# Kernel optimization log

Measured on AMD Instinct MI355X. Metric: run time of the kernel, lower is better.

Reference implementation:

```python
"""Hybrid streaming encoder trunk, one inference step for two request groups sharing the same weights.

Per layer (sandwich RMSNorm on each sub-layer):
  h = RMSNorm(x); z = h @ W_in (one combined projection, columns split into
      [pool u | hgrn q | hgrn f | hgrn i | hgrn g])
  mixer A (512 ch, 4 channel groups): trailing-window mean over 2/4/8/16 frames minus the
      frame itself (cumulative-sum form), per-group linear map, per-channel scale
  mixer B (512 ch, 4 heads x 128): HGRN2 recurrence with lower-bounded forget gate and state
      expansion, per-token exact, evaluated chunkwise (64-frame chunks), per-head RMSNorm,
      SiLU output gate
  x += RMSNorm(concat(A, B) @ W_out)
  x += RMSNorm(SwiGLU(RMSNorm(x)))

Inputs:
  x_prompt   (BATCH, SEQ, D_MODEL)         first frames of new streams (positions 0..SEQ-1)
  x_sample   (DEC_BATCH, DEC_SEQ, D_MODEL) next frames of running streams (positions PAST_LEN..)
  cache_pool (DEPTH, DEC_BATCH, 15, 512)   last 15 pooling-input rows of each running stream
  state_hgrn (DEPTH, DEC_BATCH, 4, 128, 128) HGRN2 matrix state of each running stream
  weights (leading DEPTH axis; lb_logits has DEPTH+1 rows)
Outputs (tuple):
  y_prompt          (BATCH, SEQ, D_MODEL)
  y_sample          (DEC_BATCH, DEC_SEQ, D_MODEL)
  new_pool_prompt   (DEPTH, BATCH, 15, 512)
  new_hgrn_prompt   (DEPTH, BATCH, 4, 128, 128)
  new_pool_sample   (DEPTH, DEC_BATCH, 15, 512)
  new_hgrn_sample   (DEPTH, DEC_BATCH, 4, 128, 128)
"""
import jax, jax.numpy as jnp
from jax import lax

D_MODEL = 1024
BATCH = 8
SEQ = 8192
DEPTH = 1
DEC_BATCH = 16
DEC_SEQ = 32

CHUNK = 64
D_MIX = D_MODEL
D_POOL = D_MIX // 2
D_HG = D_MIX - D_POOL
POOL_WINDOWS = (2, 4, 8, 16)
N_POOL_GROUPS = len(POOL_WINDOWS)
POOL_GROUP = D_POOL // N_POOL_GROUPS
POOL_HIST = max(POOL_WINDOWS) - 1
HG_HEAD_DIM = 128
HG_HEADS = D_HG // HG_HEAD_DIM
D_IN = D_POOL + 4 * D_HG
D_FF = -(-8 * D_MODEL // (3 * 256)) * 256
EPS = 1e-6


def rmsnorm(x, g):
    xf = x.astype(jnp.float32)
    y = xf * lax.rsqrt(jnp.mean(xf * xf, axis=-1, keepdims=True) + EPS)
    return (y * g.astype(jnp.float32)).astype(x.dtype)


def pool_mix(u_ext, n_valid, w_pool, pool_scale):
    B = u_ext.shape[0]
    L = u_ext.shape[1] - POOL_HIST
    uf = u_ext.astype(jnp.float32)
    csum = jnp.concatenate([jnp.zeros_like(uf[:, :1]), jnp.cumsum(uf, axis=1)], axis=1)
    u_cur = uf[:, POOL_HIST:]
    t = jnp.arange(L, dtype=jnp.float32)
    outs = []
    for g, w in enumerate(POOL_WINDOWS):
        sl = slice(g * POOL_GROUP, (g + 1) * POOL_GROUP)
        hi = csum[:, POOL_HIST + 1:, sl]
        lo = csum[:, POOL_HIST + 1 - w:POOL_HIST + 1 - w + L, sl]
        count = jnp.minimum(t + 1.0 + n_valid, float(w))
        outs.append((hi - lo) / count[None, :, None] - u_cur[:, :, sl])
    d = jnp.stack(outs, axis=2)
    y = jnp.einsum('blgc,gcd->blgd', d, w_pool.astype(jnp.float32)).reshape(B, L, D_POOL)
    return (y * pool_scale.astype(jnp.float32)).astype(u_ext.dtype)


def hgrn_chunk(S0, q, k, v, logf):
    C = q.shape[2]
    b = jnp.cumsum(logf, axis=2)
    causal = jnp.tril(jnp.ones((C, C), dtype=bool))
    diff = b[:, :, :, None, :] - b[:, :, None, :, :]
    decay = jnp.exp(jnp.where(causal[None, None, :, :, None], diff, -jnp.inf))
    attn = jnp.einsum('bhtk,bhsk,bhtsk->bhts', q, k, decay)
    o = jnp.einsum('bhts,bhsv->bhtv', attn, v) + jnp.einsum('bhtk,bhkv->bhtv', q * jnp.exp(b), S0)
    b_last = b[:, :, -1:, :]
    k_dec = k * jnp.exp(b_last - b)
    S1 = jnp.exp(b_last[:, :, 0, :])[..., None] * S0 + jnp.einsum('bhsk,bhsv->bhkv', k_dec, v)
    return S1, o


def hgrn_run(S0, q, k, v, logf):
    B, H, L, K = q.shape
    if L <= CHUNK:
        return hgrn_chunk(S0, q, k, v, logf)
    n = L // CHUNK

    def to_chunks(a):
        return a.reshape(B, H, n, CHUNK, a.shape[-1]).transpose(2, 0, 1, 3, 4)

    def step(S, xs):
        return hgrn_chunk(S, *xs)

    S_fin, o = lax.scan(step, S0, (to_chunks(q), to_chunks(k), to_chunks(v), to_chunks(logf)))
    o = o.transpose(1, 2, 0, 3, 4).reshape(B, H, L, -1)
    return S_fin, o


def to_heads(a):
    B, L, _ = a.shape
    return a.reshape(B, L, HG_HEADS, HG_HEAD_DIM).transpose(0, 2, 1, 3)


def layer(x, pool_hist, n_valid, S0, g_pre_mix, w_in, w_pool, pool_scale, lb, g_hg_norm,
          w_out, g_post_mix, g_pre_ffn, w_gate, w_up, w_down, g_post_ffn):
    B, L, _ = x.shape
    h = rmsnorm(x, g_pre_mix)
    z = h @ w_in
    u, zq, zf, zi, zg = jnp.split(z, [D_POOL, D_POOL + D_HG, D_POOL + 2 * D_HG, D_POOL + 3 * D_HG], axis=-1)
    u_ext = jnp.concatenate([pool_hist.astype(u.dtype), u], axis=1)
    y_pool = pool_mix(u_ext, n_valid, w_pool, pool_scale)
    new_pool = u_ext[:, -POOL_HIST:]
    lbf = lb.astype(jnp.float32)
    zff = zf.astype(jnp.float32)
    q = jax.nn.silu(zq.astype(jnp.float32))
    fgate = lbf + (1.0 - lbf) * jax.nn.sigmoid(zff)
    kin = (1.0 - lbf) * jax.nn.sigmoid(-zff)
    logf = jnp.log(fgate)
    S1, o = hgrn_run(S0.astype(jnp.float32), to_heads(q), to_heads(kin),
                     to_heads(zi.astype(jnp.float32)), to_heads(logf))
    o = rmsnorm(o.transpose(0, 2, 1, 3), g_hg_norm).reshape(B, L, D_HG)
    y_hg = (o * jax.nn.silu(zg.astype(jnp.float32))).astype(x.dtype)
    y_mix = jnp.concatenate([y_pool.astype(x.dtype), y_hg], axis=-1) @ w_out
    x = x + rmsnorm(y_mix, g_post_mix)
    h2 = rmsnorm(x, g_pre_ffn)
    f = (jax.nn.silu(h2 @ w_gate) * (h2 @ w_up)) @ w_down
    x = x + rmsnorm(f, g_post_ffn)
    return x, new_pool, S1


def setup_inputs(seed: int = 0) -> dict:
    key = jax.random.key(seed)
    ks = jax.random.split(key, 20)
    f32 = jnp.float32

    def nrm(k, shape, scale):
        return jax.random.normal(k, shape, f32) * scale

    return {
        "x_prompt": nrm(ks[0], (BATCH, SEQ, D_MODEL), 1.0),
        "x_sample": nrm(ks[1], (DEC_BATCH, DEC_SEQ, D_MODEL), 1.0),
        "cache_pool": nrm(ks[2], (DEPTH, DEC_BATCH, POOL_HIST, D_POOL), 1.0),
        "state_hgrn": nrm(ks[3], (DEPTH, DEC_BATCH, HG_HEADS, HG_HEAD_DIM, HG_HEAD_DIM), 0.5),
        "g_pre_mix": 1.0 + nrm(ks[4], (DEPTH, D_MODEL), 0.05),
        "w_in": nrm(ks[5], (DEPTH, D_MODEL, D_IN), D_MODEL ** -0.5),
        "w_pool": nrm(ks[6], (DEPTH, N_POOL_GROUPS, POOL_GROUP, POOL_GROUP), POOL_GROUP ** -0.5),
        "pool_scale": 1.0 + nrm(ks[7], (DEPTH, D_POOL), 0.05),
        "lb_logits": nrm(ks[8], (DEPTH + 1, D_HG), 0.5),
        "g_hg_norm": 1.0 + nrm(ks[9], (DEPTH, HG_HEAD_DIM), 0.05),
        "w_out": nrm(ks[10], (DEPTH, D_MIX, D_MODEL), D_MIX ** -0.5),
        "g_post_mix": 1.0 + nrm(ks[11], (DEPTH, D_MODEL), 0.05),
        "g_pre_ffn": 1.0 + nrm(ks[12], (DEPTH, D_MODEL), 0.05),
        "w_gate": nrm(ks[13], (DEPTH, D_MODEL, D_FF), D_MODEL ** -0.5),
        "w_up": nrm(ks[14], (DEPTH, D_MODEL, D_FF), D_MODEL ** -0.5),
        "w_down": nrm(ks[15], (DEPTH, D_FF, D_MODEL), D_FF ** -0.5),
        "g_post_ffn": 1.0 + nrm(ks[16], (DEPTH, D_MODEL), 0.05),
    }


def reference(x_prompt, x_sample, cache_pool, state_hgrn, g_pre_mix, w_in, w_pool, pool_scale,
              lb_logits, g_hg_norm, w_out, g_post_mix, g_pre_ffn, w_gate, w_up, w_down, g_post_ffn):
    lb_all = jnp.cumsum(jax.nn.softmax(lb_logits.astype(jnp.float32), axis=0), axis=0)
    xp = x_prompt
    xs = x_sample
    pools_p, hgrn_p, pools_s, hgrn_s = [], [], [], []
    for l in range(DEPTH):
        ws = (g_pre_mix[l], w_in[l], w_pool[l], pool_scale[l], lb_all[l], g_hg_norm[l], w_out[l],
              g_post_mix[l], g_pre_ffn[l], w_gate[l], w_up[l], w_down[l], g_post_ffn[l])
        hist0 = jnp.zeros((xp.shape[0], POOL_HIST, D_POOL), xp.dtype)
        S0 = jnp.zeros((xp.shape[0], HG_HEADS, HG_HEAD_DIM, HG_HEAD_DIM), jnp.float32)
        xp, np_p, S_p = layer(xp, hist0, 0, S0, *ws)
        xs, np_s, S_s = layer(xs, cache_pool[l], POOL_HIST, state_hgrn[l], *ws)
        pools_p.append(np_p)
        hgrn_p.append(S_p)
        pools_s.append(np_s)
        hgrn_s.append(S_s)
    new_pool_prompt = jnp.stack(pools_p, axis=0)
    new_hgrn_prompt = jnp.stack(hgrn_p, axis=0)
    new_pool_sample = jnp.stack(pools_s, axis=0)
    new_hgrn_sample = jnp.stack(hgrn_s, axis=0)
    return (xp, xs, new_pool_prompt, new_hgrn_prompt, new_pool_sample, new_hgrn_sample)
```

## Files before the change

### kernel.hip

```cpp
#include <hip/hip_runtime.h>
#include <hip/hip_cooperative_groups.h>
#include <cstdio>
#include <cstdint>
namespace cg = cooperative_groups;

#define LAS __attribute__((address_space(3)))
typedef unsigned short bf16_t;
typedef short bf16x8 __attribute__((ext_vector_type(8)));
typedef short bf16x4 __attribute__((ext_vector_type(4)));
typedef float f32x4 __attribute__((ext_vector_type(4)));
typedef float f32x2 __attribute__((ext_vector_type(2)));
typedef unsigned u32x4 __attribute__((ext_vector_type(4)));
typedef unsigned u32x2 __attribute__((ext_vector_type(2)));
typedef _Float16 f16x2 __attribute__((ext_vector_type(2)));

constexpr int DM = 1024, MP = 65536, MS = 512, MT = MP + MS;
constexpr int SEQ = 8192, DSEQ = 32, NBP = 8, NBS = 16;
constexpr int DPOOL = 512, DHG = 512, DIN = 2560, DFF = 2816, NGU = 2 * DFF;
constexpr float EPS = 1e-6f;
constexpr float LOG2E = 1.4426950408889634f, LN2 = 0.6931471805599453f;
constexpr size_t OFF_Y = 0, OFF_PP = (size_t)MT * DM, OFF_HP = OFF_PP + 8 * 15 * 512, OFF_PS = OFF_HP + 8 * 4 * 16384, OFF_HS = OFF_PS + 16 * 15 * 512;
constexpr size_t MiB = 1u << 20;
constexpr size_t WS_CTL = 0, CTL_ZERO_BYTES = 65536;
constexpr size_t WS_WIN = 2 * MiB;
constexpr size_t WS_WOUT = 8 * MiB;
constexpr size_t WS_WGU = 10 * MiB;
constexpr size_t WS_WD = 22 * MiB;
constexpr size_t WS_WP = 28 * MiB;
constexpr size_t WS_LB = 29 * MiB;
constexpr size_t WS_LD = 30 * MiB;
constexpr size_t WS_SLOC = 32 * MiB;
constexpr int TROWS = MP / 2 + MS;
__host__ __device__ constexpr int nsp_of(int team) { return team == 0 ? 2 : 0; }
__host__ __device__ constexpr int trows_of(int team) { return MP / 2 + 256 * nsp_of(team); }
constexpr size_t WS_TEAM = 64 * MiB, TEAM_BYTES = 480 * MiB;
constexpr size_t T_A = 0;
constexpr size_t T_C = 65 * MiB;
constexpr size_t T_SS = 130 * MiB;
constexpr size_t T_RS0 = T_SS + (size_t)(2.25 * 1048576);
constexpr size_t T_RS2 = T_SS + (size_t)(2.50 * 1048576);
constexpr size_t T_B = 133 * MiB;
constexpr size_t PART_B = (size_t)TROWS * 512 * 2;
constexpr size_t T_U = T_B, T_Q = T_B + PART_B, T_KIN = T_B + 2 * PART_B, T_V = T_B + 3 * PART_B, T_SG = T_B + 4 * PART_B, T_LOGF = T_B + 5 * PART_B;
constexpr size_t T_ACT = T_B;
constexpr size_t T_END = T_LOGF + (size_t)TROWS * 512 * 2;
constexpr size_t T_X1 = 328 * MiB;
constexpr size_t T_SLAB = 393 * MiB;
constexpr size_t T_XB = 405 * MiB;
constexpr size_t T_SLAB5 = T_XB;
constexpr size_t WS_END = WS_TEAM + 2 * TEAM_BYTES;
static_assert(T_END <= T_X1 && T_X1 + (size_t)TROWS * 2048 <= T_SLAB && T_SLAB + (size_t)2 * 4 * 256 * 1024 * 4 <= T_XB && T_XB + (size_t)TROWS * 2048 <= TEAM_BYTES && T_ACT + (size_t)TROWS * DFF * 2 <= T_END &&
              (size_t)2 * 11 * 256 * 1024 * 4 <= (size_t)TROWS * 2048 &&
              WS_END <= 1024 * MiB && T_A + (size_t)TROWS * 2048 <= T_C && T_C + (size_t)TROWS * 2048 <= T_SS && T_SS + (size_t)TROWS * 64 <= T_RS0 && T_RS2 + (size_t)TROWS * 4 <= T_B, "ws map");

__device__ __forceinline__ unsigned cvt_pk_bf16(float lo, float hi) { unsigned r; asm volatile("v_cvt_pk_bf16_f32 %0, %1, %2" : "=v"(r) : "v"(lo), "v"(hi)); return r; }
__device__ __forceinline__ unsigned pk_f16(float lo, float hi) { const f16x2 h = (f16x2){(_Float16)lo, (_Float16)hi}; return __builtin_bit_cast(unsigned, h); }
__device__ __forceinline__ f32x2 unpk_f16(unsigned u) { const f16x2 h = __builtin_bit_cast(f16x2, u); return (f32x2){(float)h.x, (float)h.y}; }
__device__ __forceinline__ float bf_lo(unsigned u) { return __builtin_bit_cast(float, u << 16); }
__device__ __forceinline__ float bf_hi(unsigned u) { return __builtin_bit_cast(float, u & 0xffff0000u); }
__device__ __forceinline__ float fexp2(float x) { return __builtin_amdgcn_exp2f(x); }
__device__ __forceinline__ float flog2(float x) { return __builtin_amdgcn_logf(x); }
__device__ __forceinline__ float frcp(float x) { return __builtin_amdgcn_rcpf(x); }
__device__ __forceinline__ float fsigmoid(float x) { return frcp(1.0f + fexp2(-LOG2E * x)); }
__device__ __forceinline__ float fsilu(float x) { return x * fsigmoid(x); }
__device__ __forceinline__ float wave_sum(float v) {
#pragma unroll
    for (int o = 1; o < 64; o <<= 1) v += __shfl_xor(v, o);
    return v;
}

namespace pg8 {
#define PG8_LAS __attribute__((address_space(3)))
constexpr int BM = 256, BK = 64, HALF = 128, HTB = HALF * BK * 2, STAGE_BYTES = 8 * HTB, NXT = 4  , WGM = 8;
constexpr int NPP = 256  , TPP = 128  ;
__host__ __device__ __forceinline__ int lds_byte(int r, int c) { const int st = (r >> 4) * 2 + (c >> 5), rr = r & 15, cc = c & 31, ob = rr * 64 + cc * 2; return st * 1024 + (ob ^ (((ob >> 9) & 1) << 5)); }
__host__ __device__ __forceinline__ void stage_rc(int b, int& R, int& C) { const int st = b / 1024, sb = b % 1024, swz = sb ^ (((sb >> 9) & 1) << 5); R = (st >> 1) * 16 + swz / 64; C = (st & 1) * 32 + (swz % 64) / 2; }
__host__ __device__ __forceinline__ int perm32(int rho) { const int n = rho >> 4, i = rho & 15; return 8 * (i >> 2) + 4 * n + (i & 3); }
struct Unit { int pm, pn, kt0, nkt, slab; };
struct Gemm { const bf16_t* A; const bf16_t* Bt; int M, N, K; };
struct StaticOrder {
    int nM, nN, nwg, G, c, nsl, nkt, nsp;
    __host__ __device__ void init(int nM_, int N, int K, int G_, int c_, int nsl_, int nsp_ = 0) { nM = nM_; nN = N / BM; nwg = nM * nN; G = G_; c = c_; nsl = nsl_; nkt = K / BK; nsp = nsp_; }
    __host__ __device__ bool next(int i, Unit& u) const {
        const long L = (long)i * G + c;
        if (L >= nwg) { int s = (int)(L - nwg); if (s >= nsp * nsl * nN) return false;
            const int sp = s / (nsl * nN); s -= sp * nsl * nN;
            u.pm = 128 + sp; u.pn = s % nN; u.kt0 = 4 * (s / nN); u.nkt = 4; u.slab = 1 + sp * nsl + s / nN; return true; }
        int wgid = (int)L; { const int q = nwg / NXT, r = nwg % NXT, xcd = wgid % NXT, off = wgid / NXT; wgid = (xcd < r ? xcd * (q + 1) : r * (q + 1) + (xcd - r) * q) + off; }
        const int nig = WGM * nN, gid = wgid / nig, fm = gid * WGM, gsz = (nM - fm) < WGM ? (nM - fm) : WGM;
        u.pm = fm + ((wgid % nig) % gsz);
        u.pn = (wgid % nig) / gsz; u.kt0 = 0; u.nkt = nkt; u.slab = 0; return true;
    }
    __device__ __forceinline__ void a_ready(const Unit&) const {}
    __device__ __forceinline__ void done(const Unit&) const {}
};

constexpr int EPI_STG_OFF = 131072 + 256, EPI_STG_WAVE = 16 * 144;
__device__ __forceinline__ void store_lines16(PG8_LAS unsigned char* T, const u32x4& w0, const u32x4& w1, bf16_t* dst, size_t pitch, int fr, int fq) {
    *(PG8_LAS u32x4*)(T + fr * 144 + 16 * fq) = w0; *(PG8_LAS u32x4*)(T + fr * 144 + 64 + 16 * fq) = w1;
    asm volatile("" ::: "memory");
    const int l = fq * 16 + fr, rr = l >> 3, ch = l & 7;
    const u32x4 a = *(const PG8_LAS u32x4*)(T + rr * 144 + 16 * ch), b = *(const PG8_LAS u32x4*)(T + (rr + 8) * 144 + 16 * ch);
    asm volatile("" ::: "memory");
    *(u32x4*)(dst + (size_t)rr * pitch + 8 * ch) = a; *(u32x4*)(dst + (size_t)(rr + 8) * pitch + 8 * ch) = b;
}

struct EpiZ {
    static constexpr bool PERM = true, AFTER_DRAIN = false;
    unsigned char* tws; const float* LB; PG8_LAS unsigned char* stg;
    __device__ __forceinline__ void operator()(const f32x4 (&acc)[2][2][4][2], const Unit& u, int wr, int wc, int fr, int fq) const {
        bf16_t* const U = (bf16_t*)(tws + T_U); bf16_t* const Q = (bf16_t*)(tws + T_Q); bf16_t* const V = (bf16_t*)(tws + T_V); bf16_t* const SG = (bf16_t*)(tws + T_SG);
        bf16_t* const LOGF = (bf16_t*)(tws + T_LOGF);
        PG8_LAS unsigned char* T = stg + (wr * 4 + wc) * EPI_STG_WAVE;
        const int rowg = u.pm * BM + wr * 64;
        const int type = u.pn >> 1;
        const int colw = (u.pn & 1) * 256 + wc * 64;
        if (type == 2) {
            f32x4 lbv[2][2];
#pragma unroll
            for (int bj = 0; bj < 2; ++bj) { lbv[bj][0] = *(const f32x4*)(LB + colw + bj * 32 + 8 * fq); lbv[bj][1] = *(const f32x4*)(LB + colw + bj * 32 + 8 * fq + 4); }
#pragma unroll
            for (int ai = 0; ai < 2; ++ai)
#pragma unroll
                for (int m = 0; m < 4; ++m) { const size_t ro = (size_t)(rowg + ai * HALF + m * 16) * 512 + colw;
                    u32x4 lw[2];
#pragma unroll
                    for (int bj = 0; bj < 2; ++bj) { f32x4 lf[2];
#pragma unroll
                        for (int n = 0; n < 2; ++n)
#pragma unroll
                            for (int e = 0; e < 4; ++e) { const float z = acc[ai][bj][m][n][e], lb = lbv[bj][n][e], s = fsigmoid(z), oml = 1.0f - lb;
                                lf[n][e] = flog2(lb + oml * s); }
                        lw[bj].x = pk_f16(lf[0][0], lf[0][1]); lw[bj].y = pk_f16(lf[0][2], lf[0][3]); lw[bj].z = pk_f16(lf[1][0], lf[1][1]); lw[bj].w = pk_f16(lf[1][2], lf[1][3]); }
                    store_lines16(T, lw[0], lw[1], LOGF + ro, 512, fr, fq);
                    asm volatile("" ::: "memory"); }
        } else {
            bf16_t* O = type == 0 ? U : (type == 1 ? Q : (type == 3 ? V : SG));
            const bool act = (type == 1) || (type == 4);
#pragma unroll
            for (int ai = 0; ai < 2; ++ai)
#pragma unroll
                for (int m = 0; m < 4; ++m) { const size_t ro = (size_t)(rowg + ai * HALF + m * 16) * 512 + colw;
                    u32x4 w[2];
#pragma unroll
                    for (int bj = 0; bj < 2; ++bj) { f32x4 v0 = acc[ai][bj][m][0], v1 = acc[ai][bj][m][1];
                        if (act) {
#pragma unroll
                            for (int e = 0; e < 4; ++e) { v0[e] = fsilu(v0[e]); v1[e] = fsilu(v1[e]); } }
                        w[bj].x = cvt_pk_bf16(v0[0], v0[1]); w[bj].y = cvt_pk_bf16(v0[2], v0[3]); w[bj].z = cvt_pk_bf16(v1[0], v1[1]); w[bj].w = cvt_pk_bf16(v1[2], v1[3]); }
                    store_lines16(T, w[0], w[1], O + ro, 512, fr, fq);
                    asm volatile("" ::: "memory"); }
        }
    }
};
struct EpiAct {
    static constexpr bool PERM = true, AFTER_DRAIN = false;
    bf16_t* ACT;
    __device__ __forceinline__ void operator()(const f32x4 (&acc)[2][2][4][2], const Unit& u, int wr, int wc, int fr, int fq) const {
        const int kt = u.pn * 2 + (wc >> 1);
        const int ob = fr * 64 + fq * 16, inb = ob ^ (((ob >> 9) & 1) << 5);
#pragma unroll
        for (int ai = 0; ai < 2; ++ai)
#pragma unroll
            for (int m = 0; m < 4; ++m) {
                unsigned char* p = (unsigned char*)ACT + ((size_t)(u.pm * 2 + ai) * (DFF / 64) + kt) * 16384 + ((wr * 4 + m) * 2 + (wc & 1)) * 1024 + inb;
                f32x4 a0, a1;
#pragma unroll
                for (int e = 0; e < 4; ++e) {
                    a0[e] = (acc[ai][0][m][0][e] * acc[ai][1][m][0][e]) * frcp(1.0f + fexp2(acc[ai][0][m][0][e]));
                    a1[e] = (acc[ai][0][m][1][e] * acc[ai][1][m][1][e]) * frcp(1.0f + fexp2(acc[ai][0][m][1][e])); }
                u32x4 w; w.x = cvt_pk_bf16(a0[0], a0[1]); w.y = cvt_pk_bf16(a0[2], a0[3]); w.z = cvt_pk_bf16(a1[0], a1[1]); w.w = cvt_pk_bf16(a1[2], a1[3]);
                *(u32x4*)p = w; }
    }
};
struct EpiRow {
    static constexpr bool PERM = true, AFTER_DRAIN = false;
    bf16_t* O; float* SS; float* SLAB; PG8_LAS unsigned char* stg;
    __device__ __forceinline__ void operator()(const f32x4 (&acc)[2][2][4][2], const Unit& u, int wr, int wc, int fr, int fq) const {
        if (u.slab) {
            float* base = SLAB + (size_t)(u.slab - 1) * 256 * DM + u.pn * BM + wc * 64 + 8 * fq;
#pragma unroll
            for (int ai = 0; ai < 2; ++ai)
#pragma unroll
                for (int m = 0; m < 4; ++m) { float* p = base + (size_t)(wr * 64 + fr + ai * HALF + m * 16) * DM;
#pragma unroll
                    for (int bj = 0; bj < 2; ++bj) { *(f32x4*)(p + bj * 32) = acc[ai][bj][m][0]; *(f32x4*)(p + bj * 32 + 4) = acc[ai][bj][m][1]; }
                    asm volatile("" ::: "memory"); }
            return;
        }
        PG8_LAS unsigned char* T = stg + (wr * 4 + wc) * EPI_STG_WAVE;
        const int rowg = u.pm * BM + wr * 64, colw = u.pn * BM + wc * 64;
#pragma unroll
        for (int ai = 0; ai < 2; ++ai)
#pragma unroll
            for (int m = 0; m < 4; ++m) { const int row = rowg + ai * HALF + m * 16; float s = 0.f; u32x4 w[2];
#pragma unroll
                for (int bj = 0; bj < 2; ++bj) { const f32x4 v0 = acc[ai][bj][m][0], v1 = acc[ai][bj][m][1];
                    s += (v0[0] * v0[0] + v0[1] * v0[1]) + (v0[2] * v0[2] + v0[3] * v0[3]) + (v1[0] * v1[0] + v1[1] * v1[1]) + (v1[2] * v1[2] + v1[3] * v1[3]);
                    w[bj].x = cvt_pk_bf16(v0[0], v0[1]); w[bj].y = cvt_pk_bf16(v0[2], v0[3]); w[bj].z = cvt_pk_bf16(v1[0], v1[1]); w[bj].w = cvt_pk_bf16(v1[2], v1[3]); }
                store_lines16(T, w[0], w[1], O + (size_t)row * DM + colw, DM, fr, fq);
                s += __shfl_xor(s, 16); s += __shfl_xor(s, 32);
                if (fq == 0) SS[(size_t)(row >> 4) * 256 + (u.pn * 4 + wc) * 16 + fr] = s; }
    }
};

template <class Epi, class Sched, bool ALIGN_EPI = false, bool SP2 = false, bool ATILED = false>
__device__ __forceinline__ void gemm_phase(PG8_LAS unsigned char* lds, const Gemm g, const Sched& S, const Epi& E) {
    int tid = threadIdx.x; asm volatile("" : "+v"(tid));
    const int wid = __builtin_amdgcn_readfirstlane(tid >> 6), lane = tid & 63, wr = wid >> 2, wc = wid & 3, fr = lane & 15, fq = lane >> 4;
    const int K = g.K;
    unsigned voffA[2], voffB[2];
#pragma unroll
    for (int i = 0; i < 2; ++i) { int R, C; stage_rc(tid * 16 + i * 8192, R, C);
        voffA[i] = ATILED ? (unsigned)(tid * 16 + i * 8192) : (unsigned)(R * K + C) * 2u; voffB[i] = (unsigned)(tid * 16 + i * 8192); }
    const size_t kstep = ATILED ? (size_t)16384 : (size_t)(BK * 2);
    const size_t hstep = ATILED ? (size_t)(K / BK) * 16384 : (size_t)HALF * K * 2;
    const size_t kstepB = 16384, qstep = (size_t)(K / BK) * 16384, tstepB = 2 * qstep;
    const size_t tstep = 2 * hstep;
    const unsigned ldsw = (unsigned)wid * 1024u;
    const int aoff = lds_byte(wr * 64 + fr, fq * 8), boff = lds_byte(wc * 32 + fr, fq * 8);
#define PG8_SA(b, h) (((b) * 2 + (h)) * HTB)
#define PG8_SB(b, h) ((4 + (b) * 2 + (h)) * HTB)
#define PG8_STAGE(bufoff, gbase, voff) do { _Pragma("unroll") for (int _i = 0; _i < 2; ++_i) \
        __builtin_amdgcn_global_load_lds((const unsigned*)((const char*)(gbase) + (voff)[_i]), (PG8_LAS unsigned*)(lds + (bufoff) + ldsw + _i * 8192), 16, 0, 0); } while (0)
#define PG8_LDA(dst, b, h) do { _Pragma("unroll") for (int m = 0; m < 4; ++m) _Pragma("unroll") for (int k = 0; k < 2; ++k) dst[m][k] = *(const PG8_LAS bf16x8*)(lds + PG8_SA(b, h) + aoff + m * 2048 + k * 1024); } while (0)
#define PG8_LDB(dst, b, h) do { _Pragma("unroll") for (int n = 0; n < 2; ++n) _Pragma("unroll") for (int k = 0; k < 2; ++k) dst[n][k] = *(const PG8_LAS bf16x8*)(lds + PG8_SB(b, h) + boff + n * 2048 + k * 1024); } while (0)
#define PG8_MMA(ai, bj, At, Bt) do { __builtin_amdgcn_s_setprio(1); _Pragma("unroll") for (int m = 0; m < 4; ++m) _Pragma("unroll") for (int n = 0; n < 2; ++n) _Pragma("unroll") for (int k = 0; k < 2; ++k) \
        acc[ai][bj][m][n] = __builtin_amdgcn_mfma_f32_16x16x32_bf16(Bt[n][k], At[m][k], acc[ai][bj][m][n], 0, 0, 0); __builtin_amdgcn_s_setprio(0); } while (0)
#define PG8_WAIT_V(n) asm volatile("s_waitcnt vmcnt(" #n ")" ::: "memory")
#define PG8_WAIT_L(n) asm volatile("s_waitcnt lgkmcnt(" #n ")" ::: "memory")
#define PG8_BAR __builtin_amdgcn_s_barrier()
#define PG8_SCHED __builtin_amdgcn_sched_barrier(0)
    Unit cur, nxt; int ui = 0;
    if (!S.next(0, cur)) return;
    f32x4 acc[2][2][4][2];
#pragma unroll
    for (int a = 0; a < 2; ++a)
#pragma unroll
        for (int b = 0; b < 2; ++b)
#pragma unroll
            for (int m = 0; m < 4; ++m)
#pragma unroll
                for (int n = 0; n < 2; ++n) acc[a][b][m][n] = (f32x4){0.f, 0.f, 0.f, 0.f};
    bf16x8 At[4][2], B0[2][2], B1[2][2];
    const char* cA = (const char*)g.A + (size_t)cur.pm * tstep + (size_t)cur.kt0 * kstep; const char* cB = (const char*)g.Bt + (size_t)cur.pn * tstepB + (size_t)cur.kt0 * kstepB;
    S.a_ready(cur);
    if constexpr (SP2) {
        PG8_STAGE(PG8_SB(0, 0), cB, voffB); PG8_STAGE(PG8_SB(0, 1), cB + qstep, voffB); PG8_STAGE(PG8_SA(0, 0), cA, voffA); PG8_STAGE(PG8_SA(0, 1), cA + hstep, voffA);
        if (wr == 1) PG8_BAR;
        PG8_WAIT_V(2); PG8_BAR;
        PG8_STAGE(PG8_SB(1, 0), cB + kstepB, voffB); PG8_STAGE(PG8_SA(1, 0), cA + kstep, voffA); PG8_STAGE(PG8_SB(1, 1), cB + qstep + kstepB, voffB);
        PG8_WAIT_V(6); PG8_BAR;
    } else {
        PG8_STAGE(PG8_SB(0, 0), cB, voffB); PG8_STAGE(PG8_SA(0, 0), cA, voffA); PG8_STAGE(PG8_SB(0, 1), cB + qstep, voffB); PG8_STAGE(PG8_SA(0, 1), cA + hstep, voffA);
        if (wr == 1) PG8_BAR;
        PG8_WAIT_V(4); PG8_BAR;
        PG8_STAGE(PG8_SB(1, 0), cB + kstepB, voffB); PG8_STAGE(PG8_SA(1, 0), cA + kstep, voffA); PG8_STAGE(PG8_SB(1, 1), cB + qstep + kstepB, voffB);
        PG8_WAIT_V(6); PG8_BAR;
    }
    for (;;) {
        const bool has_next = S.next(ui + 1, nxt);
        const char* nA = has_next ? (const char*)g.A + (size_t)nxt.pm * tstep + (size_t)nxt.kt0 * kstep : cA; const char* nB = has_next ? (const char*)g.Bt + (size_t)nxt.pn * tstepB + (size_t)nxt.kt0 * kstepB : cB;
        const int nt = cur.nkt;
        for (int t = 0; t < nt; t += 2) {
            const bool last = (t == nt - 2);
            const char* a1 = cA + (size_t)(t + 1) * kstep;
            const char* a2 = last ? nA : cA + (size_t)(t + 2) * kstep; const char* b2 = last ? nB : cB + (size_t)(t + 2) * kstepB;
            const char* a3 = a2 + kstep; const char* b3 = b2 + kstepB;
            if (last && has_next) S.a_ready(nxt);
            if constexpr (SP2) {
            PG8_LDB(B0, 0, 0); PG8_LDB(B1, 0, 1); PG8_SCHED; PG8_LDA(At, 0, 0); PG8_STAGE(PG8_SA(1, 1), a1 + hstep, voffA);
            PG8_WAIT_V(8); PG8_WAIT_L(0); PG8_BAR; PG8_MMA(0, 0, At, B0); PG8_MMA(0, 1, At, B1); PG8_BAR; PG8_SCHED;
            PG8_LDA(At, 0, 1); PG8_STAGE(PG8_SB(0, 0), b2, voffB); PG8_STAGE(PG8_SB(0, 1), b2 + qstep, voffB); PG8_STAGE(PG8_SA(0, 0), a2, voffA);
            PG8_WAIT_V(8); PG8_WAIT_L(0); PG8_BAR; PG8_MMA(1, 0, At, B0); PG8_MMA(1, 1, At, B1); PG8_BAR; PG8_SCHED;
            PG8_LDB(B0, 1, 0); PG8_LDB(B1, 1, 1); PG8_SCHED; PG8_LDA(At, 1, 0); PG8_STAGE(PG8_SA(0, 1), a2 + hstep, voffA);
            PG8_WAIT_V(8); PG8_WAIT_L(0); PG8_BAR; PG8_MMA(0, 0, At, B0); PG8_MMA(0, 1, At, B1); PG8_BAR; PG8_SCHED;
            PG8_LDA(At, 1, 1); PG8_STAGE(PG8_SB(1, 0), b3, voffB); PG8_STAGE(PG8_SB(1, 1), b3 + qstep, voffB); PG8_STAGE(PG8_SA(1, 0), a3, voffA);
            PG8_WAIT_V(8); PG8_WAIT_L(0); PG8_BAR; PG8_MMA(1, 0, At, B0); PG8_MMA(1, 1, At, B1); PG8_BAR; PG8_SCHED;
            } else {
            PG8_LDB(B0, 0, 0); PG8_SCHED; PG8_LDA(At, 0, 0); PG8_STAGE(PG8_SA(1, 1), a1 + hstep, voffA);
            PG8_WAIT_L(8); PG8_BAR; PG8_WAIT_L(0); PG8_MMA(0, 0, At, B0); PG8_BAR; PG8_SCHED;
            PG8_LDB(B1, 0, 1); PG8_STAGE(PG8_SB(0, 0), b2, voffB);
            PG8_BAR; PG8_WAIT_L(0); PG8_MMA(0, 1, At, B1); PG8_BAR;
            PG8_LDA(At, 0, 1); PG8_STAGE(PG8_SA(0, 0), a2, voffA);
            PG8_BAR; PG8_WAIT_L(0); PG8_MMA(1, 0, At, B0); PG8_BAR; PG8_SCHED;
            PG8_STAGE(PG8_SB(0, 1), b2 + qstep, voffB);
            PG8_WAIT_V(6); PG8_BAR; PG8_MMA(1, 1, At, B1); PG8_BAR;
            PG8_LDB(B0, 1, 0); PG8_SCHED; PG8_LDA(At, 1, 0); PG8_STAGE(PG8_SA(0, 1), a2 + hstep, voffA);
            PG8_WAIT_L(8); PG8_BAR; PG8_WAIT_L(0); PG8_MMA(0, 0, At, B0); PG8_BAR; PG8_SCHED;
            PG8_LDB(B1, 1, 1); PG8_STAGE(PG8_SB(1, 0), b3, voffB);
            PG8_BAR; PG8_WAIT_L(0); PG8_MMA(0, 1, At, B1); PG8_BAR;
            PG8_LDA(At, 1, 1); PG8_STAGE(PG8_SA(1, 0), a3, voffA);
            PG8_BAR; PG8_WAIT_L(0); PG8_MMA(1, 0, At, B0); PG8_BAR; PG8_SCHED;
            PG8_STAGE(PG8_SB(1, 1), b3 + qstep, voffB);
            PG8_WAIT_V(6); PG8_BAR; PG8_MMA(1, 1, At, B1); PG8_BAR;
            }
        }
        if constexpr (ALIGN_EPI) { if (wr == 0) PG8_BAR; }
        if constexpr (!Epi::AFTER_DRAIN) { E(acc, cur, wr, wc, fr, fq); S.done(cur); }
        if (!has_next) break;
#pragma unroll
        for (int a = 0; a < 2; ++a)
#pragma unroll
            for (int b = 0; b < 2; ++b)
#pragma unroll
                for (int m = 0; m < 4; ++m)
#pragma unroll
                    for (int n = 0; n < 2; ++n) acc[a][b][m][n] = (f32x4){0.f, 0.f, 0.f, 0.f};
        cur = nxt; cA = nA; cB = nB; ++ui;
        if constexpr (ALIGN_EPI) { if (wr == 1) PG8_BAR; }
    }
    PG8_WAIT_V(0);
    if constexpr (!ALIGN_EPI) { if (wr == 0) PG8_BAR; }
    PG8_BAR;
#undef PG8_SA
#undef PG8_SB
#undef PG8_STAGE
#undef PG8_LDA
#undef PG8_LDB
#undef PG8_MMA
#undef PG8_WAIT_V
#undef PG8_WAIT_L
#undef PG8_BAR
#undef PG8_SCHED
}
}

struct Args {
    const float* in[17];
    float* out; unsigned char* ws;
};
static_assert(sizeof(Args) == 19 * 8, "no padding");
typedef const __attribute__((address_space(4))) Args* ArgP;
__device__ __forceinline__ ArgP get_args() { ArgP p = (ArgP)__builtin_amdgcn_kernarg_segment_ptr(); asm volatile("" : "+s"(p)); return p; }
__device__ __forceinline__ int opaque_tid() { int t = threadIdx.x; asm volatile("" : "+v"(t)); return t; }
enum { I_XP = 0, I_XS, I_CACHE, I_STATE, I_GPRE, I_WIN, I_WPOOL, I_PSCALE, I_LBL, I_GHG, I_WOUT, I_GPOST, I_GPFFN, I_WG, I_WU, I_WD, I_GPOSTF };

constexpr int LDS_BYTES = 151552;

template <int MODE>
__device__ __forceinline__ void transpose_item(const float* W, int K, int N, bf16_t* WT, LAS float* scr, int item, int lane, const float* gk = nullptr) {
    const int nblk = N / 32, kb = item / nblk, nb = item % nblk, k0 = 64 * kb, n0 = 32 * nb;
    {
        const int rr = lane >> 3, cc = lane & 7;
        f32x4 v[8];
#pragma unroll
        for (int i = 0; i < 8; ++i) v[i] = *(const f32x4*)(W + (size_t)(k0 + 8 * i + rr) * N + n0 + 4 * cc);
#pragma unroll
        for (int i = 0; i < 8; ++i) { const int kk = 8 * i + rr; const float gs = (gk ? gk[k0 + kk] : 1.0f) * (MODE == 1 ? -LOG2E : (MODE == 2 ? -LN2 : 1.0f));
            scr[kk * 33 + 4 * cc + 0] = v[i].x * gs; scr[kk * 33 + 4 * cc + 1] = v[i].y * gs; scr[kk * 33 + 4 * cc + 2] = v[i].z * gs; scr[kk * 33 + 4 * cc + 3] = v[i].w * gs; }
    }
    asm volatile("s_waitcnt lgkmcnt(0)" ::: "memory");
    const int c = lane & 7;
#pragma unroll
    for (int j = 0; j < 4; ++j) { const int n = (lane >> 3) + 8 * j; const LAS float* s = scr + (8 * c) * 33 + n;
        u32x4 o; o.x = cvt_pk_bf16(s[0 * 33], s[1 * 33]); o.y = cvt_pk_bf16(s[2 * 33], s[3 * 33]); o.z = cvt_pk_bf16(s[4 * 33], s[5 * 33]); o.w = cvt_pk_bf16(s[6 * 33], s[7 * 33]);
        if (MODE == 3) { *(u32x4*)(WT + (size_t)(n0 + n) * K + k0 + 8 * c) = o; }
        else {
            int pn, w, h;
            if (MODE == 0) { pn = n0 >> 8; w = (n0 >> 6) & 3; h = (n0 >> 5) & 1; }
            else { pn = n0 >> 7; w = (n0 >> 5) & 3; h = MODE - 1; }
            const int R = 32 * w + 16 * ((n >> 2) & 1) + ((n >> 3) << 2) + (n & 3);
            unsigned char* img = (unsigned char*)WT + ((size_t)(pn * 2 + h) * (K / 64) + kb) * 16384;
            *(u32x4*)(img + pg8::lds_byte(R, 8 * c)) = o;
        }
    }
    asm volatile("s_waitcnt lgkmcnt(0)" ::: "memory");
}
__device__ __forceinline__ const float* xrow_ptr(const float* xp, const float* xs, int m) { return m < MP ? xp + (size_t)m * DM : xs + (size_t)(m - MP) * DM; }

__device__ __forceinline__ int team_row(int t, int r) { return r < MP / 2 ? t * (MP / 2) + r : MP + (r - MP / 2); }
__device__ __forceinline__ int team_panel(int t, int p) { return p < 128 ? t * 128 + p : 256 + t; }

template <int PART>
__device__ __forceinline__ void p0_weights(ArgP ap, LAS unsigned char* lds, int tid, int wave, int lane, int gw, int NGW) {
    unsigned char* ws = ap->ws;
    LAS float* scr = (LAS float*)(lds + wave * 16384);
    constexpr int I_IN = 16 * 80, I_OUT = 16 * 32, I_G = 16 * 88, I_D = 44 * 32, I_P = 8;
    if (PART == 0) {
        constexpr int NITEMS = I_IN + I_OUT + 4 * I_P;
        for (int it = gw; it < NITEMS; it += NGW) {
            int r = it;
            if (r < I_IN) { transpose_item<0>(ap->in[I_WIN], DM, DIN, (bf16_t*)(ws + WS_WIN), scr, r, lane); continue; } r -= I_IN;
            if (r < I_OUT) { transpose_item<0>(ap->in[I_WOUT], DM, DM, (bf16_t*)(ws + WS_WOUT), scr, r, lane); continue; } r -= I_OUT;
            { const int g = r / I_P; transpose_item<3>(ap->in[I_WPOOL] + g * 16384, 128, 128, (bf16_t*)(ws + WS_WP) + g * 16384, scr, r % I_P, lane); }
        }
        if (blockIdx.x == 0) {
            const float l0 = ap->in[I_LBL][tid], l1 = ap->in[I_LBL][512 + tid];
            ((float*)(ws + WS_LB))[tid] = frcp(1.0f + fexp2((l1 - l0) * LOG2E));
        }
    } else {
        constexpr int NITEMS = 2 * I_G + I_D;
        for (int it = gw; it < NITEMS; it += NGW) {
            int r = it;
            if (r < I_G) { transpose_item<1>(ap->in[I_WG], DM, DFF, (bf16_t*)(ws + WS_WGU), scr, r, lane, ap->in[I_GPFFN]); continue; } r -= I_G;
            if (r < I_G) { transpose_item<2>(ap->in[I_WU], DM, DFF, (bf16_t*)(ws + WS_WGU), scr, r, lane, ap->in[I_GPFFN]); continue; } r -= I_G;
            transpose_item<0>(ap->in[I_WD], DFF, DM, (bf16_t*)(ws + WS_WD), scr, r, lane);
        }
    }
}
constexpr int RW = 4;
static_assert(TROWS % RW == 0 && (MP / 2) % RW == 0, "rows per wave step");
__device__ __forceinline__ void p0_xn(ArgP ap, int t, int gw, int NGW, int lane) {
    unsigned char* tw = ap->ws + WS_TEAM + (size_t)t * TEAM_BYTES;
    bf16_t* XB = (bf16_t*)(tw + T_XB); float* RS0 = (float*)(tw + T_RS0);
    const float* xp = ap->in[I_XP]; const float* xs = ap->in[I_XS];
    f32x4 gv[4];
#pragma unroll
    for (int j = 0; j < 4; ++j) gv[j] = ((const f32x4*)ap->in[I_GPRE] + lane)[64 * j];
    for (int r0 = gw * RW; r0 < trows_of(t); r0 += NGW * RW) {
        f32x4 v[RW][4];
#pragma unroll
        for (int i = 0; i < RW; ++i) { const f32x4* xr = (const f32x4*)xrow_ptr(xp, xs, team_row(t, r0 + i)) + lane;
#pragma unroll
            for (int j = 0; j < 4; ++j) v[i][j] = xr[64 * j]; }
#pragma unroll
        for (int i = 0; i < RW; ++i) { float s = 0.f;
#pragma unroll
            for (int j = 0; j < 4; ++j) s += (v[i][j].x * v[i][j].x + v[i][j].y * v[i][j].y) + (v[i][j].z * v[i][j].z + v[i][j].w * v[i][j].w);
            const float rs = 1.0f / sqrtf(wave_sum(s) * (1.0f / DM) + EPS);
            if (lane == 0) RS0[r0 + i] = rs;
            u32x2* o8 = (u32x2*)(XB + (size_t)(r0 + i) * DM) + lane;
#pragma unroll
            for (int j = 0; j < 4; ++j) { u32x2 w; w.x = cvt_pk_bf16(v[i][j].x * rs * gv[j].x, v[i][j].y * rs * gv[j].y); w.y = cvt_pk_bf16(v[i][j].z * rs * gv[j].z, v[i][j].w * rs * gv[j].w); o8[64 * j] = w; } }
    }
}
__device__ __forceinline__ float sum16(float v) { v += __shfl_xor(v, 1); v += __shfl_xor(v, 2); v += __shfl_xor(v, 4); v += __shfl_xor(v, 8); return v; }

constexpr int H_QT = 0;
constexpr int H_KT = 17408;
constexpr int H_KD = 34816;
constexpr int H_VT = 53248;
constexpr int H_AM = 71680;
constexpr int H_PART = 80896;
constexpr int H_DEC = 84992;
constexpr int H_EBR = 85504;
constexpr int H_SSQ = 86016;
constexpr int H_DECS = 90112;
constexpr int H_GT = 90112 + 7 * 512;
constexpr int H_YT = H_GT + 64 * 272;
constexpr int H_GHG = H_YT + 64 * 272;
constexpr int H_END = H_GHG + 512;
static_assert(H_END <= 131072, "hgrn lds");
#define LDS_BAR() do { asm volatile("s_waitcnt lgkmcnt(0)" ::: "memory"); __builtin_amdgcn_s_barrier(); asm volatile("" ::: "memory"); } while (0)

struct HgrnIO {
    const unsigned* Q; const unsigned* V; const unsigned* SG;
    const unsigned* LOGF;
    bf16_t* YCAT; const float* ghg;
};
enum { HM_LOCAL = 0, HM_SAMPLE = 2, HM_FINAL = 3 };
struct HRaw { unsigned lf[8], qq[8], vv[8]; };
template <int MODE, int NTOK>
__device__ __forceinline__ void hg_load(HRaw& R, const HgrnIO& io, int crow, int h, int wave, int cp) {
    constexpr bool FULL = (MODE == HM_SAMPLE || MODE == HM_FINAL);
    const int hoff = h * 64 + cp;
    if (NTOK == 64 || wave < NTOK / 8) {
#pragma unroll
        for (int j = 0; j < 8; ++j) { const size_t r = (size_t)(crow + 8 * wave + j);
            R.lf[j] = io.LOGF[r * 256 + hoff]; R.vv[j] = io.V[r * 256 + hoff]; R.qq[j] = FULL ? io.Q[r * 256 + hoff] : 0u; }
    } else {
#pragma unroll
        for (int j = 0; j < 8; ++j) { R.lf[j] = 0u; R.vv[j] = 0u; R.qq[j] = 0u; }
    }
}
template <int NTOK>
__device__ __forceinline__ void hg_epi(LAS unsigned char* lds, int par, const f32x4 (&acc)[4], int wave, int fr, int g4) {
    LAS float* SSQ = (LAS float*)(lds + H_SSQ); LAS bf16_t* YT = (LAS bf16_t*)(lds + H_YT); const LAS bf16_t* GT = (const LAS bf16_t*)(lds + H_GT);
    f32x4 a0[4], a1[4]; u32x2 sg[4];
    const f32x4 ghv = *(const LAS f32x4*)(lds + H_GHG + (16 * wave + 4 * g4) * 4);
#pragma unroll
    for (int ti = 0; ti < 4; ++ti) { const int t = 16 * ti + fr;
        a0[ti] = *(const LAS f32x4*)(SSQ + par * 512 + t * 8); a1[ti] = *(const LAS f32x4*)(SSQ + par * 512 + t * 8 + 4);
        sg[ti] = *(const LAS u32x2*)(GT + t * 136 + 16 * wave + 4 * g4); }
    __builtin_amdgcn_sched_barrier(0);
#pragma unroll
    for (int ti = 0; ti < 4; ++ti) { const int t = 16 * ti + fr;
        const float rs = __builtin_amdgcn_rsqf(((a0[ti][0] + a0[ti][1]) + (a0[ti][2] + a0[ti][3]) + (a1[ti][0] + a1[ti][1]) + (a1[ti][2] + a1[ti][3])) * (1.0f / 128.0f) + EPS);
        const float y0 = acc[ti][0] * rs * ghv[0] * bf_lo(sg[ti].x), y1 = acc[ti][1] * rs * ghv[1] * bf_hi(sg[ti].x);
        const float y2 = acc[ti][2] * rs * ghv[2] * bf_lo(sg[ti].y), y3 = acc[ti][3] * rs * ghv[3] * bf_hi(sg[ti].y);
        u32x2 w_; w_.x = cvt_pk_bf16(y0, y1); w_.y = cvt_pk_bf16(y2, y3);
        *(LAS u32x2*)(YT + t * 136 + 16 * wave + 4 * g4) = w_; }
}
template <int NTOK>
__device__ __forceinline__ void hg_flush(LAS unsigned char* lds, const HgrnIO& io, int crow, int h, int wave, int lane) {
    LAS bf16_t* YT = (LAS bf16_t*)(lds + H_YT);
#pragma unroll
    for (int p = 0; p < 2; ++p) { const int t = 8 * wave + 4 * p + (lane >> 4), ch = lane & 15;
        const u32x4 o = *(const LAS u32x4*)(YT + t * 136 + 8 * ch);
        if (NTOK == 64 || t < NTOK) *(u32x4*)(io.YCAT + (size_t)(crow + t) * DM + 512 + h * 128 + 8 * ch) = o; }
}
__device__ __forceinline__ void hg_prefix(LAS unsigned char* lds, const HRaw& R, int wave, int cp) {
    f32x2 t = unpk_f16(R.lf[0]);
#pragma unroll
    for (int j = 1; j < 8; ++j) t += unpk_f16(R.lf[j]);
    *(LAS f32x2*)((LAS float*)(lds + H_PART) + wave * 128 + 2 * cp) = t;
}
template <int MODE>
__device__ __forceinline__ void hg_estage(LAS unsigned char* lds, const HRaw& R, float (&ldacc)[2], int wave, int cp) {
    constexpr bool FULL = (MODE == HM_SAMPLE || MODE == HM_FINAL);
    LAS bf16_t* QT = (LAS bf16_t*)(lds + H_QT); LAS bf16_t* KT = (LAS bf16_t*)(lds + H_KT); LAS bf16_t* KD = (LAS bf16_t*)(lds + H_KD); LAS bf16_t* VT = (LAS bf16_t*)(lds + H_VT);
    LAS float* PART = (LAS float*)(lds + H_PART); LAS float* DEC = (LAS float*)(lds + H_DEC); LAS float* EBR = (LAS float*)(lds + H_EBR);
    f32x2 off = (f32x2){0.f, 0.f}, bref = off, blast = off, own = off;
#pragma unroll
    for (int w2 = 0; w2 < 8; ++w2) { const f32x2 t = *(const LAS f32x2*)(PART + w2 * 128 + 2 * cp); if (w2 < wave) off += t; if (w2 == wave) own = t; if (w2 < 4) bref += t; blast += t; }
    const f32x2 edl = (f32x2){fexp2(blast.x - bref.x), fexp2(blast.y - bref.y)};
    f32x2 fj[8]; float kt0[8], kt1[8];
    f32x2 r = (f32x2){fexp2(bref.x - off.x - own.x), fexp2(bref.y - off.y - own.y)};
#pragma unroll
    for (int j = 7; j >= 0; --j) { const f32x2 lfj = unpk_f16(R.lf[j]); fj[j] = (f32x2){fexp2(lfj.x), fexp2(lfj.y)};
        kt0[j] = (1.0f - fj[j].x) * r.x; kt1[j] = (1.0f - fj[j].y) * r.y;
        r *= fj[j]; }
    unsigned kd0[4], kd1[4], v0[4], v1[4];
    float kdp0 = 0.f, kdp1 = 0.f; unsigned vlo = 0u;
    f32x2 e = (f32x2){fexp2(off.x - bref.x), fexp2(off.y - bref.y)};
#pragma unroll
    for (int j = 0; j < 8; ++j) {
        const float k0 = kt0[j], k1 = kt1[j];
        const int t = 8 * wave + j;
        if (FULL) {
            e *= fj[j];
            *(LAS unsigned*)(QT + t * 136 + 2 * cp) = cvt_pk_bf16(bf_lo(R.qq[j]) * e.x, bf_hi(R.qq[j]) * e.y);
            *(LAS unsigned*)(KT + t * 136 + 2 * cp) = cvt_pk_bf16(k0, k1);
        }
        const float d0 = k0 * edl.x, d1 = k1 * edl.y;
        if (j & 1) { kd0[j >> 1] = cvt_pk_bf16(kdp0, d0); kd1[j >> 1] = cvt_pk_bf16(kdp1, d1); v0[j >> 1] = (vlo & 0xffffu) | (R.vv[j] << 16); v1[j >> 1] = (vlo >> 16) | (R.vv[j] & 0xffff0000u); }
        else { kdp0 = d0; kdp1 = d1; vlo = R.vv[j]; }
    }
    *(LAS u32x4*)(KD + (2 * cp) * 72 + 8 * wave) = (u32x4){kd0[0], kd0[1], kd0[2], kd0[3]};
    *(LAS u32x4*)(KD + (2 * cp + 1) * 72 + 8 * wave) = (u32x4){kd1[0], kd1[1], kd1[2], kd1[3]};
    *(LAS u32x4*)(VT + (2 * cp) * 72 + 8 * wave) = (u32x4){v0[0], v0[1], v0[2], v0[3]};
    *(LAS u32x4*)(VT + (2 * cp + 1) * 72 + 8 * wave) = (u32x4){v1[0], v1[1], v1[2], v1[3]};
    if (wave == 0) { *(LAS f32x2*)(DEC + 2 * cp) = (f32x2){fexp2(blast.x), fexp2(blast.y)}; if (FULL) *(LAS f32x2*)(EBR + 2 * cp) = (f32x2){fexp2(bref.x), fexp2(bref.y)}; ldacc[0] += blast.x; ldacc[1] += blast.y; }
}
template <int MODE>
__device__ __forceinline__ void hg_stepA(LAS unsigned char* lds, f32x4 (&S)[8], f32x4 (&accO)[4], bf16x8 (&vf)[2], int wave, int fr, int g4) {
    constexpr bool FULL = (MODE == HM_SAMPLE || MODE == HM_FINAL);
    LAS bf16_t* QT = (LAS bf16_t*)(lds + H_QT); LAS bf16_t* KT = (LAS bf16_t*)(lds + H_KT); LAS bf16_t* KD = (LAS bf16_t*)(lds + H_KD);
    LAS bf16_t* VT = (LAS bf16_t*)(lds + H_VT); LAS bf16_t* AM = (LAS bf16_t*)(lds + H_AM);
    LAS float* DEC = (LAS float*)(lds + H_DEC); LAS float* EBR = (LAS float*)(lds + H_EBR);
    if (FULL) {
#pragma unroll
        for (int rep = 0; rep < 2; ++rep) {
            const int idx = wave + 8 * rep;
            if (idx < 10) {
                const int ti = idx >= 6 ? 3 : (idx >= 3 ? 2 : (idx >= 1 ? 1 : 0)), sj = idx - ti * (ti + 1) / 2;
                f32x4 a4 = (f32x4){0.f, 0.f, 0.f, 0.f}, a5 = a4;
                bf16x8 af[4], bfr[4];
#pragma unroll
                for (int ks = 0; ks < 4; ++ks) { af[ks] = *(const LAS bf16x8*)(QT + (16 * ti + fr) * 136 + 32 * ks + 8 * g4); bfr[ks] = *(const LAS bf16x8*)(KT + (16 * sj + fr) * 136 + 32 * ks + 8 * g4); }
                __builtin_amdgcn_sched_barrier(0);
                a4 = __builtin_amdgcn_mfma_f32_16x16x32_bf16(af[0], bfr[0], a4, 0, 0, 0); a5 = __builtin_amdgcn_mfma_f32_16x16x32_bf16(af[1], bfr[1], a5, 0, 0, 0);
                a4 = __builtin_amdgcn_mfma_f32_16x16x32_bf16(af[2], bfr[2], a4, 0, 0, 0); a5 = __builtin_amdgcn_mfma_f32_16x16x32_bf16(af[3], bfr[3], a5, 0, 0, 0);
                a4 += a5;
                const int s = 16 * sj + fr;
#pragma unroll
                for (int r = 0; r < 4; ++r) { const int t = 16 * ti + 4 * g4 + r; const float v = (s <= t) ? a4[r] : 0.f; AM[t * 72 + s] = (bf16_t)(cvt_pk_bf16(v, 0.f) & 0xffffu); }
            }
        }
    }
#pragma unroll
    for (int ks = 0; ks < 2; ++ks) vf[ks] = *(const LAS bf16x8*)(VT + (16 * wave + fr) * 72 + 32 * ks + 8 * g4);
    f32x4 eb[4][2]; u32x2 qv[4][4][2];
    f32x4 dvv[4][2]; bf16x8 kf[4][2][2];
#define HG_LOADQ(ks) do { eb[ks][0] = *(const LAS f32x4*)(EBR + 32 * (ks) + 4 * g4); eb[ks][1] = *(const LAS f32x4*)(EBR + 32 * (ks) + 16 + 4 * g4); \
        _Pragma("unroll") for (int ti = 0; ti < 4; ++ti) { qv[ks][ti][0] = *(const LAS u32x2*)(QT + (16 * ti + fr) * 136 + 32 * (ks) + 4 * g4); qv[ks][ti][1] = *(const LAS u32x2*)(QT + (16 * ti + fr) * 136 + 32 * (ks) + 16 + 4 * g4); } } while (0)
#define HG_COMPQ(ks) do { const f32x4 s0 = S[2 * (ks)] * eb[ks][0], s1 = S[2 * (ks) + 1] * eb[ks][1]; \
        u32x4 sw; sw.x = cvt_pk_bf16(s0[0], s0[1]); sw.y = cvt_pk_bf16(s0[2], s0[3]); sw.z = cvt_pk_bf16(s1[0], s1[1]); sw.w = cvt_pk_bf16(s1[2], s1[3]); \
        const bf16x8 sa = __builtin_bit_cast(bf16x8, sw); \
        _Pragma("unroll") for (int ti = 0; ti < 4; ++ti) { const bf16x8 qf = __builtin_bit_cast(bf16x8, ((u32x4){qv[ks][ti][0].x, qv[ks][ti][0].y, qv[ks][ti][1].x, qv[ks][ti][1].y})); \
            accO[ti] = __builtin_amdgcn_mfma_f32_16x16x32_bf16(sa, qf, accO[ti], 0, 0, 0); } } while (0)
#define HG_LOADK(g) do { _Pragma("unroll") for (int q = 0; q < 2; ++q) { dvv[g][q] = *(const LAS f32x4*)(DEC + 16 * (2 * (g) + q) + 4 * g4); \
        _Pragma("unroll") for (int ks = 0; ks < 2; ++ks) kf[g][q][ks] = *(const LAS bf16x8*)(KD + (16 * (2 * (g) + q) + fr) * 72 + 32 * ks + 8 * g4); } } while (0)
#define HG_COMPK(g) do { _Pragma("unroll") for (int q = 0; q < 2; ++q) { S[2 * (g) + q] = S[2 * (g) + q] * dvv[g][q]; \
        _Pragma("unroll") for (int ks = 0; ks < 2; ++ks) S[2 * (g) + q] = __builtin_amdgcn_mfma_f32_16x16x32_bf16(kf[g][q][ks], vf[ks], S[2 * (g) + q], 0, 0, 0); } } while (0)
#define HG_SB() __builtin_amdgcn_sched_barrier(0)
    if (FULL) {
#pragma unroll
        for (int ti = 0; ti < 4; ++ti) accO[ti] = (f32x4){0.f, 0.f, 0.f, 0.f};
        HG_LOADQ(0); HG_LOADQ(1); HG_SB();
        HG_COMPQ(0); HG_SB(); HG_LOADQ(2); HG_SB();
        HG_COMPQ(1); HG_SB(); HG_LOADQ(3); HG_SB();
        HG_COMPQ(2); HG_SB(); HG_LOADK(0); HG_SB();
        HG_COMPQ(3); HG_SB(); HG_LOADK(1); HG_SB();
    } else { HG_LOADK(0); HG_LOADK(1); HG_SB(); }
    HG_COMPK(0); HG_SB(); HG_LOADK(2); HG_SB();
    HG_COMPK(1); HG_SB(); HG_LOADK(3); HG_SB();
    HG_COMPK(2); HG_COMPK(3);
#undef HG_LOADQ
#undef HG_COMPQ
#undef HG_LOADK
#undef HG_COMPK
#undef HG_SB
}
__device__ __forceinline__ void hg_stepB(LAS unsigned char* lds, f32x4 (&accO)[4], const bf16x8 (&vf)[2], int par, int wave, int fr, int g4) {
    LAS bf16_t* AM = (LAS bf16_t*)(lds + H_AM); LAS float* SSQ = (LAS float*)(lds + H_SSQ);
    bf16x8 bfr[4][2];
#pragma unroll
    for (int ti = 0; ti < 4; ++ti)
#pragma unroll
        for (int ks = 0; ks < 2; ++ks) { if (ks == 1 && ti < 2) continue; bfr[ti][ks] = *(const LAS bf16x8*)(AM + (16 * ti + fr) * 72 + 32 * ks + 8 * g4); }
    __builtin_amdgcn_sched_barrier(0);
#pragma unroll
    for (int ks = 0; ks < 2; ++ks)
#pragma unroll
        for (int ti = 0; ti < 4; ++ti) { if (ks == 1 && ti < 2) continue; accO[ti] = __builtin_amdgcn_mfma_f32_16x16x32_bf16(vf[ks], bfr[ti][ks], accO[ti], 0, 0, 0); }
    float pz[4];
#pragma unroll
    for (int ti = 0; ti < 4; ++ti) pz[ti] = (accO[ti][0] * accO[ti][0] + accO[ti][1] * accO[ti][1]) + (accO[ti][2] * accO[ti][2] + accO[ti][3] * accO[ti][3]);
    const bool hi2 = (g4 & 2) != 0, hi1 = (g4 & 1) != 0;
    const float k0 = hi2 ? pz[2] : pz[0], k1 = hi2 ? pz[3] : pz[1], s0 = hi2 ? pz[0] : pz[2], s1 = hi2 ? pz[1] : pz[3];
    const float r0 = __shfl_xor(s0, 32), r1 = __shfl_xor(s1, 32);
    const float u0 = k0 + r0, u1 = k1 + r1;
    const float keep = hi1 ? u1 : u0, send = hi1 ? u0 : u1;
    const float tot = keep + __shfl_xor(send, 16);
    SSQ[par * 512 + (16 * g4 + fr) * 8 + wave] = tot;
}
template <int NTOK>
__device__ __forceinline__ void hg_gates_load(u32x4 (&gr)[2], const HgrnIO& io, int crow, int h, int wave, int lane) {
#pragma unroll
    for (int p = 0; p < 2; ++p) { const int t = 8 * wave + 4 * p + (lane >> 4), ch = lane & 15;
        gr[p] = (NTOK == 64 || t < NTOK) ? *(const u32x4*)(io.SG + (size_t)(crow + t) * 256 + h * 64 + 4 * ch) : (u32x4){0u, 0u, 0u, 0u}; }
}
__device__ __forceinline__ void hg_gates_put(LAS unsigned char* lds, const u32x4 (&gr)[2], int wave, int lane) {
#pragma unroll
    for (int p = 0; p < 2; ++p) { const int t = 8 * wave + 4 * p + (lane >> 4), ch = lane & 15; *(LAS u32x4*)((LAS bf16_t*)(lds + H_GT) + t * 136 + 8 * ch) = gr[p]; }
}
template <int MODE, int NTOK>
__device__ __forceinline__ void hg_step(LAS unsigned char* lds, const HgrnIO& io, HRaw& Rn, int c, int nch, int row0, int h, f32x4 (&S)[8], float (&ldacc)[2],
                                        f32x4 (&accP)[4], int wave, int lane) {
    constexpr bool FULL = (MODE == HM_SAMPLE || MODE == HM_FINAL);
    const int cp = lane, fr = lane & 15, g4 = lane >> 4, crow = row0 + 64 * c, par = c & 1;
    const bool more = c + 1 < nch;
    bf16x8 vf[2]; u32x4 gr[2];
    if (FULL) {
        if (c > 0) hg_epi<NTOK>(lds, par ^ 1, accP, wave, fr, g4);
        hg_gates_load<NTOK>(gr, io, crow, h, wave, lane);
    }
    hg_stepA<MODE>(lds, S, accP, vf, wave, fr, g4);
    if (more) hg_prefix(lds, Rn, wave, cp);
    LDS_BAR();
    if (FULL) { if (c > 0) hg_flush<NTOK>(lds, io, crow - 64, h, wave, lane); hg_stepB(lds, accP, vf, par, wave, fr, g4); hg_gates_put(lds, gr, wave, lane); }
    if (more) {
        hg_estage<MODE>(lds, Rn, ldacc, wave, cp);
        if (c + 3 < nch) hg_load<MODE, NTOK>(Rn, io, crow + 192, h, wave, cp);
    }
    LDS_BAR();
}
template <int MODE, int NTOK>
__device__ __forceinline__ void hgrn_chunks(LAS unsigned char* lds, const HgrnIO& io, int row0, int nch, int h, f32x4 (&S)[8], float (&ldacc)[2], int tid, int wave, int lane) {
    constexpr bool FULL = (MODE == HM_SAMPLE || MODE == HM_FINAL);
    const int fr = lane & 15, g4 = lane >> 4;
    if (FULL) {
        if (tid < 128) ((LAS float*)(lds + H_GHG))[tid] = io.ghg[tid];
        for (int i = tid; i < 9216 / 4; i += 512) ((LAS unsigned*)(lds + H_AM))[i] = 0u;
    }
    HRaw RA, RB;
    hg_load<MODE, NTOK>(RA, io, row0, h, wave, lane);
    if (nch > 1) hg_load<MODE, NTOK>(RB, io, row0 + 64, h, wave, lane);
    f32x4 accP[4];
#pragma unroll
    for (int ti = 0; ti < 4; ++ti) accP[ti] = (f32x4){0.f, 0.f, 0.f, 0.f};
    { hg_prefix(lds, RA, wave, lane); LDS_BAR(); hg_estage<MODE>(lds, RA, ldacc, wave, lane); if (nch > 2) hg_load<MODE, NTOK>(RA, io, row0 + 128, h, wave, lane); LDS_BAR(); }
    for (int c = 0; c < nch; c += 2) {
        hg_step<MODE, NTOK>(lds, io, RB, c, nch, row0, h, S, ldacc, accP, wave, lane);
        if (c + 1 < nch) hg_step<MODE, NTOK>(lds, io, RA, c + 1, nch, row0, h, S, ldacc, accP, wave, lane);
    }
    if (FULL) { hg_epi<NTOK>(lds, (nch - 1) & 1, accP, wave, fr, g4); LDS_BAR(); hg_flush<NTOK>(lds, io, row0 + 64 * (nch - 1), h, wave, lane); }
    LDS_BAR();
}

constexpr int L_KD = 0;
constexpr int L_VT = 34816;
static_assert(L_VT + 34816 <= H_PART, "local128 lds");
struct HRawL { unsigned lf[16], vv[16]; };
__device__ __forceinline__ void hl_load(HRawL& R, const HgrnIO& io, int crow, int h, int wave, int cp) {
    const int hoff = h * 64 + cp;
#pragma unroll
    for (int j = 0; j < 16; ++j) { const size_t r = (size_t)(crow + 16 * wave + j); R.lf[j] = io.LOGF[r * 256 + hoff]; R.vv[j] = io.V[r * 256 + hoff]; }
}
__device__ __forceinline__ void hl_prefix(LAS unsigned char* lds, const HRawL& R, int wave, int cp) {
    f32x2 t = unpk_f16(R.lf[0]);
#pragma unroll
    for (int j = 1; j < 16; ++j) t += unpk_f16(R.lf[j]);
    *(LAS f32x2*)((LAS float*)(lds + H_PART) + wave * 128 + 2 * cp) = t;
}
__device__ __forceinline__ void hl_estage(LAS unsigned char* lds, const HRawL& R, float (&ldacc)[2], int wave, int cp) {
    LAS bf16_t* KD = (LAS bf16_t*)(lds + L_KD); LAS bf16_t* VT = (LAS bf16_t*)(lds + L_VT);
    LAS float* PART = (LAS float*)(lds + H_PART); LAS float* DEC = (LAS float*)(lds + H_DEC);
    f32x2 off = (f32x2){0.f, 0.f}, blast = off, own = off;
#pragma unroll
    for (int w2 = 0; w2 < 8; ++w2) { const f32x2 t = *(const LAS f32x2*)(PART + w2 * 128 + 2 * cp); if (w2 < wave) off += t; if (w2 == wave) own = t; blast += t; }
    unsigned kd0[8], kd1[8], v0[8], v1[8];
    float kp0 = 0.f, kp1 = 0.f; unsigned vhi = 0u;
    f32x2 r = (f32x2){fexp2(blast.x - off.x - own.x), fexp2(blast.y - off.y - own.y)};
#pragma unroll
    for (int j = 15; j >= 0; --j) {
        const f32x2 lfj = unpk_f16(R.lf[j]); const f32x2 f = (f32x2){fexp2(lfj.x), fexp2(lfj.y)};
        const float d0 = (1.0f - f.x) * r.x, d1 = (1.0f - f.y) * r.y;
        r *= f;
        if (j & 1) { kp0 = d0; kp1 = d1; vhi = R.vv[j]; }
        else { kd0[j >> 1] = cvt_pk_bf16(d0, kp0); kd1[j >> 1] = cvt_pk_bf16(d1, kp1); v0[j >> 1] = (R.vv[j] & 0xffffu) | (vhi << 16); v1[j >> 1] = (R.vv[j] >> 16) | (vhi & 0xffff0000u); }
    }
#pragma unroll
    for (int q = 0; q < 2; ++q) {
        *(LAS u32x4*)(KD + (2 * cp) * 136 + 16 * wave + 8 * q) = (u32x4){kd0[4 * q], kd0[4 * q + 1], kd0[4 * q + 2], kd0[4 * q + 3]};
        *(LAS u32x4*)(KD + (2 * cp + 1) * 136 + 16 * wave + 8 * q) = (u32x4){kd1[4 * q], kd1[4 * q + 1], kd1[4 * q + 2], kd1[4 * q + 3]};
        *(LAS u32x4*)(VT + (2 * cp) * 136 + 16 * wave + 8 * q) = (u32x4){v0[4 * q], v0[4 * q + 1], v0[4 * q + 2], v0[4 * q + 3]};
        *(LAS u32x4*)(VT + (2 * cp + 1) * 136 + 16 * wave + 8 * q) = (u32x4){v1[4 * q], v1[4 * q + 1], v1[4 * q + 2], v1[4 * q + 3]};
    }
    if (wave == 0) { *(LAS f32x2*)(DEC + 2 * cp) = (f32x2){fexp2(blast.x), fexp2(blast.y)}; ldacc[0] += blast.x; ldacc[1] += blast.y; }
}
__device__ __forceinline__ void hl_step3(LAS unsigned char* lds, f32x4 (&S)[8], int wave, int fr, int g4) {
    LAS bf16_t* KD = (LAS bf16_t*)(lds + L_KD); LAS bf16_t* VT = (LAS bf16_t*)(lds + L_VT); LAS float* DEC = (LAS float*)(lds + H_DEC);
    bf16x8 vf[4];
#pragma unroll
    for (int ks = 0; ks < 4; ++ks) vf[ks] = *(const LAS bf16x8*)(VT + (16 * wave + fr) * 136 + 32 * ks + 8 * g4);
#pragma unroll
    for (int kt = 0; kt < 8; ++kt) {
        const f32x4 dv = *(const LAS f32x4*)(DEC + 16 * kt + 4 * g4);
        S[kt] = S[kt] * dv;
#pragma unroll
        for (int ks = 0; ks < 4; ++ks) {
            const bf16x8 af = *(const LAS bf16x8*)(KD + (16 * kt + fr) * 136 + 32 * ks + 8 * g4);
            S[kt] = __builtin_amdgcn_mfma_f32_16x16x32_bf16(af, vf[ks], S[kt], 0, 0, 0);
        }
    }
}
__device__ __forceinline__ void hl_step(LAS unsigned char* lds, const HgrnIO& io, HRawL& Rn, int c, int nch, int row0, int h, f32x4 (&S)[8], float (&ldacc)[2], int wave, int lane) {
    const bool more = c + 1 < nch;
    hl_step3(lds, S, wave, lane & 15, lane >> 4);
    if (more) hl_prefix(lds, Rn, wave, lane);
    LDS_BAR();
    if (more) { hl_estage(lds, Rn, ldacc, wave, lane); if (c + 3 < nch) hl_load(Rn, io, row0 + 128 * (c + 3), h, wave, lane); }
    LDS_BAR();
}
__device__ __forceinline__ void hgrn_local128(LAS unsigned char* lds, const HgrnIO& io, int row0, int nch, int h, f32x4 (&S)[8], float (&ldacc)[2], int wave, int lane) {
    HRawL RA, RB;
    hl_load(RA, io, row0, h, wave, lane);
    hl_load(RB, io, row0 + 128, h, wave, lane);
    { hl_prefix(lds, RA, wave, lane); LDS_BAR(); hl_estage(lds, RA, ldacc, wave, lane); hl_load(RA, io, row0 + 256, h, wave, lane); LDS_BAR(); }
    for (int c = 0; c < nch; c += 2) {
        hl_step(lds, io, RB, c, nch, row0, h, S, ldacc, wave, lane);
        hl_step(lds, io, RA, c + 1, nch, row0, h, S, ldacc, wave, lane);
    }
    LDS_BAR();
}

__device__ __forceinline__ void state_load(const float* src, f32x4 (&S)[8], int wave, int lane) {
    const int fr = lane & 15, g4 = lane >> 4;
#pragma unroll
    for (int kt = 0; kt < 8; ++kt)
#pragma unroll
        for (int r = 0; r < 4; ++r) S[kt][r] = src[(16 * kt + 4 * g4 + r) * 128 + 16 * wave + fr];
}
__device__ __forceinline__ void state_store(float* dst, const f32x4 (&S)[8], int wave, int lane) {
    const int fr = lane & 15, g4 = lane >> 4;
#pragma unroll
    for (int kt = 0; kt < 8; ++kt)
#pragma unroll
        for (int r = 0; r < 4; ++r) dst[(16 * kt + 4 * g4 + r) * 128 + 16 * wave + fr] = S[kt][r];
}

constexpr int PL_WP = 0;
constexpr int PL_DT = 34816;
constexpr int PL_END = PL_DT + 256 * 272;
static_assert(PL_END <= 131072, "pool lds");
constexpr int CW_POOL = 64;
template <int W>
__device__ __forceinline__ void pool_dtile(LAS bf16_t* DT, const unsigned* U, const float* cache, float* outp, int m0, int g, int team, int wave, int lane) {
    const int cp = lane, mrow = m0 + 32 * wave;
    const bool is_s = mrow >= MP / 2;
    int pos0, seqrow0, sb = 0, bb = 0;
    if (!is_s) { pos0 = mrow & (SEQ - 1); seqrow0 = mrow - pos0; bb = team * 4 + (mrow >> 13); } else { sb = (mrow - MP / 2) >> 5; pos0 = 0; seqrow0 = mrow; }
    const int ucol = g * 64 + cp;
    f32x2 uv[47];
#pragma unroll
    for (int i = 16 - W; i < 15; ++i) {
        const int pos = pos0 - 15 + i, pc = pos < 0 ? 0 : pos;
        int ci = 15 + pos; ci = ci < 0 ? 0 : (ci > 14 ? 14 : ci);
        const unsigned w = U[(size_t)(seqrow0 + pc) * 256 + ucol];
        const f32x2 cv = *(const f32x2*)(cache + (size_t)(sb * 15 + ci) * 512 + 2 * ucol);
        f32x2 r = (f32x2){bf_lo(w), bf_hi(w)};
        if (pos < 0) r = is_s ? cv : (f32x2){0.f, 0.f};
        uv[i] = r;
    }
#pragma unroll
    for (int i = 15; i < 47; ++i) { const unsigned w = U[(size_t)(seqrow0 + pos0 + i - 15) * 256 + ucol]; uv[i] = (f32x2){bf_lo(w), bf_hi(w)}; }
    f32x2 sum = (f32x2){0.f, 0.f};
#pragma unroll
    for (int i = 16 - W; i < 15; ++i) sum += uv[i];
#pragma unroll
    for (int t = 0; t < 32; ++t) {
        const int pos = pos0 + t;
        const f32x2 u = uv[15 + t];
        sum += u;
        const int cnt = is_s ? W : (pos + 1 < W ? pos + 1 : W);
        const float ic = 1.0f / (float)cnt;
        const f32x2 d = sum * ic - u;
        sum -= uv[15 + t - W + 1];
        *(LAS unsigned*)(DT + (32 * wave + t) * 136 + 2 * cp) = cvt_pk_bf16(d.x, d.y);
        if (!is_s && pos >= SEQ - 15) *(f32x2*)(outp + OFF_PP + (size_t)(bb * 15 + pos - (SEQ - 15)) * 512 + 2 * ucol) = u;
        if (is_s && pos >= DSEQ - 15) *(f32x2*)(outp + OFF_PS + (size_t)(sb * 15 + pos - (DSEQ - 15)) * 512 + 2 * ucol) = u;
    }
}
__device__ __forceinline__ void pool_phase(LAS unsigned char* lds, ArgP ap, volatile LAS unsigned* MISC, int team, int tl, int tid, int wave, int lane) {
    unsigned char* ws = ap->ws; float* outp = ap->out;
    unsigned char* tws = ws + WS_TEAM + (size_t)team * TEAM_BYTES;
    const unsigned* U = (const unsigned*)(tws + T_U);
    const bf16_t* WPT = (const bf16_t*)(ws + WS_WP);
    bf16_t* YCAT = (bf16_t*)(tws + T_A);
    unsigned* ctl = (unsigned*)(ws + WS_CTL);
    const float* cache = ap->in[I_CACHE];
    LAS bf16_t* WP = (LAS bf16_t*)(lds + PL_WP); LAS bf16_t* DT = (LAS bf16_t*)(lds + PL_DT);
    const int fr = lane & 15, g4 = lane >> 4;
    int g = tl & 3, loaded = -1, tries = 0, slot = 0;
    while (tries < 4) {
        if (tid == 0) MISC[4 + slot] = __hip_atomic_fetch_add(ctl + CW_POOL * (1 + 4 * team + g), 1u, __ATOMIC_RELAXED, __HIP_MEMORY_SCOPE_AGENT);
        __syncthreads();
        const int it = (int)MISC[4 + slot]; slot ^= 1;
        if (it >= 128 + nsp_of(team)) { g = (g + 1) & 3; ++tries; continue; }
        if (loaded != g) {
            for (int i = tid; i < 128 * 16; i += 512) { const int r = i >> 4, c = i & 15; *(LAS u32x4*)(WP + r * 136 + 8 * c) = *(const u32x4*)(WPT + (size_t)g * 16384 + r * 128 + 8 * c); }
            loaded = g;
            __syncthreads();
        }
        const int m0 = it * 256;
        switch (g) {
            case 0: pool_dtile<2>(DT, U, cache, outp, m0, g, team, wave, lane); break;
            case 1: pool_dtile<4>(DT, U, cache, outp, m0, g, team, wave, lane); break;
            case 2: pool_dtile<8>(DT, U, cache, outp, m0, g, team, wave, lane); break;
            default: pool_dtile<16>(DT, U, cache, outp, m0, g, team, wave, lane); break;
        }
        asm volatile("s_waitcnt lgkmcnt(0)" ::: "memory");
        bf16x8 bfr[2][4];
#pragma unroll
        for (int tt = 0; tt < 2; ++tt)
#pragma unroll
            for (int ks = 0; ks < 4; ++ks) bfr[tt][ks] = *(const LAS bf16x8*)(DT + (32 * wave + 16 * tt + fr) * 136 + 32 * ks + 8 * g4);
        const float* psc = ap->in[I_PSCALE] + g * 128;
#pragma unroll 2
        for (int nb = 0; nb < 8; ++nb) {
            bf16x8 af[4];
#pragma unroll
            for (int ks = 0; ks < 4; ++ks) af[ks] = *(const LAS bf16x8*)(WP + (16 * nb + fr) * 136 + 32 * ks + 8 * g4);
            const f32x4 sc = *(const f32x4*)(psc + 16 * nb + 4 * g4);
#pragma unroll
            for (int tt = 0; tt < 2; ++tt) {
                f32x4 acc = (f32x4){0.f, 0.f, 0.f, 0.f};
#pragma unroll
                for (int ks = 0; ks < 4; ++ks) acc = __builtin_amdgcn_mfma_f32_16x16x32_bf16(af[ks], bfr[tt][ks], acc, 0, 0, 0);
                acc = acc * sc;
                u32x2 w; w.x = cvt_pk_bf16(acc[0], acc[1]); w.y = cvt_pk_bf16(acc[2], acc[3]);
                *(LAS u32x2*)(DT + (32 * wave + 16 * tt + fr) * 136 + 16 * nb + 4 * g4) = w;
            }
        }
        asm volatile("" ::: "memory");
#pragma unroll
        for (int p = 0; p < 8; ++p) { const int row = 32 * wave + 4 * p + (lane >> 4), ch = lane & 15;
            const u32x4 o = *(const LAS u32x4*)(DT + row * 136 + 8 * ch);
            *(u32x4*)(YCAT + (size_t)(m0 + row) * DM + g * 128 + 8 * ch) = o; }
        asm volatile("" ::: "memory");
    }
    __syncthreads();
}

constexpr int CW_BAR = 1024;
#define XB_TMO      128
#define XB_XCNT(j)  (256  + 64 * (j))
#define XB_XSUB(j)  (1280 + 64 * (j))
#define XB_XGEN(j)  (2304 + 64 * (j))
#define XB_TOP      3328
#define XB_TOPGEN   3392
#define XCD_BAR_WORDS 3456
#define XB_SPIN_CAP (1u << 20)
constexpr unsigned TEAM_WGS = 128;
__device__ __forceinline__ unsigned xb_ld(unsigned* p)              { return __hip_atomic_load(p, __ATOMIC_RELAXED, __HIP_MEMORY_SCOPE_AGENT); }
__device__ __forceinline__ unsigned xb_add(unsigned* p, unsigned v) { return __hip_atomic_fetch_add(p, v, __ATOMIC_RELAXED, __HIP_MEMORY_SCOPE_AGENT); }
__device__ __forceinline__ unsigned xb_xcc_id() { return (unsigned)__builtin_amdgcn_s_getreg((3 << 11) | 20) & 0xFu; }
#define XB_SPIN(cond, bar) do { unsigned _sp = 0; while (cond) { __builtin_amdgcn_s_sleep(1); \
    if ((++_sp & 255u) == 0u) { if (xb_ld(&(bar)[XB_TMO])) break; if (_sp > XB_SPIN_CAP) { atomicAdd(&(bar)[XB_TMO], 1u); break; } } } } while (0)
struct XcdBarrier { unsigned* bar; unsigned x; volatile LAS unsigned* st; unsigned G; };
__device__ __forceinline__ XcdBarrier xcd_barrier_post(unsigned* bar, volatile LAS unsigned* st, unsigned G) {
    XcdBarrier b; b.bar = bar; b.x = xb_xcc_id(); b.st = st; b.G = G;
    if (threadIdx.x == 0) (void)xb_add(&bar[XB_XCNT(b.x)], 1u);
    return b;
}
__device__ __forceinline__ void xcd_barrier_complete(unsigned* bar, unsigned x, unsigned G, unsigned& nloc, unsigned& nx) {
    unsigned sum, cnt, mine, sp = 0u;
    for (;;) {
        sum = 0u; cnt = 0u; mine = 0u;
#pragma unroll
        for (unsigned j = 0; j < 16; ++j) { const unsigned c = xb_ld(&bar[XB_XCNT(j)]); sum += c; cnt += (c > 0u) ? 1u : 0u; mine = (j == x) ? c : mine; }
        if (sum == G) break;
        __builtin_amdgcn_s_sleep(1);
        if ((++sp & 255u) == 0u) { if (xb_ld(&bar[XB_TMO])) break; if (sp > XB_SPIN_CAP) { atomicAdd(&bar[XB_TMO], 1u); break; } }
    }
    nloc = mine > 0u ? mine : 1u; nx = cnt > 0u ? cnt : 1u;
}
__device__ __forceinline__ void xcd_barrier(const XcdBarrier& b) {
    asm volatile("s_waitcnt vmcnt(0)" ::: "memory");
    __syncthreads();
    if (threadIdx.x == 0) {
        unsigned* bar = b.bar;
        __builtin_amdgcn_s_waitcnt(0);
        unsigned nloc = b.st[0], nx = b.st[1];
        if (nloc == 0u) { xcd_barrier_complete(bar, b.x, b.G, nloc, nx); b.st[0] = nloc; b.st[1] = nx; }
        const unsigned old = xb_add(&bar[XB_XSUB(b.x)], 1u);
        const unsigned gen = old / nloc;
        if (old + 1u == (gen + 1u) * nloc) {
            __builtin_amdgcn_fence(__ATOMIC_RELEASE, "agent");
            asm volatile("s_waitcnt vmcnt(0)" ::: "memory");
            const unsigned og = xb_add(&bar[XB_TOP], 1u);
            const unsigned tg = og / nx;
            if (og + 1u == (tg + 1u) * nx) xb_add(&bar[XB_TOPGEN], 1u);
            else XB_SPIN(xb_ld(&bar[XB_TOPGEN]) == tg, bar);
            __builtin_amdgcn_fence(__ATOMIC_ACQUIRE, "agent");
            xb_add(&bar[XB_XGEN(b.x)], 1u);
            asm volatile("s_waitcnt vmcnt(0)" ::: "memory");
        } else {
            XB_SPIN(xb_ld(&bar[XB_XGEN(b.x)]) == gen, bar);
            __builtin_amdgcn_fence(__ATOMIC_ACQUIRE, "agent");
            asm volatile("s_waitcnt vmcnt(0)" ::: "memory");
        }
    }
    __syncthreads();
}
constexpr int MISC_OFF = 131072;

constexpr int CW_ROWQ = 12288, CW_FLAG = 12288 + 512, CW_WFLAG = CW_FLAG + 128;
constexpr int P1_TAIL_UNITS = (128 + 2) * (DIN / 256) - 10 * 128;
static_assert(P1_TAIL_UNITS == 20 && CW_WFLAG * 4 + 4 <= (int)CTL_ZERO_BYTES, "P1 tail");
#define ROWQ_BEGIN(qw) { int _slot = 0; unsigned _nxt = 0u; if (tid == 0) MISC[10] = __hip_atomic_fetch_add((qw), 1u, __ATOMIC_RELAXED, __HIP_MEMORY_SCOPE_AGENT); LDS_BAR(); int _blk = (int)MISC[10]; \
    while (_blk < (MP / 2) / 32) { if (tid == 0) _nxt = __hip_atomic_fetch_add((qw), 1u, __ATOMIC_RELAXED, __HIP_MEMORY_SCOPE_AGENT); const int r0 = _blk * 32 + wave * RW;
#define ROWQ_END() _slot ^= 1; if (tid == 0) MISC[10 + _slot] = _nxt; LDS_BAR(); _blk = (int)MISC[10 + _slot]; } }
__device__ __forceinline__ void p5b_rows(unsigned char* twb, int tt, int r0, float* outp, const f32x4 (&g3)[4], int lane) {
    const bf16_t* FB = (const bf16_t*)(twb + T_C); const bf16_t* X1 = (const bf16_t*)(twb + T_X1); const float* SS = (const float*)(twb + T_SS); const float* RS2 = (const float*)(twb + T_RS2);
    u32x2 xv[RW][4], y[RW][4]; float ssp[RW], r2v[RW];
    { const f32x4 sv = *(const f32x4*)(SS + (size_t)(r0 >> 4) * 256 + (lane & 15) * 16 + (r0 & 15)); ssp[0] = sv[0]; ssp[1] = sv[1]; ssp[2] = sv[2]; ssp[3] = sv[3]; }
#pragma unroll
    for (int i = 0; i < RW; ++i) { const int r = r0 + i; const u32x2* xr = (const u32x2*)(X1 + (size_t)r * DM) + lane; const u32x2* fr_ = (const u32x2*)(FB + (size_t)r * DM) + lane;
        r2v[i] = RS2[r];
#pragma unroll
        for (int j = 0; j < 4; ++j) { xv[i][j] = xr[64 * j]; y[i][j] = fr_[64 * j]; } }
#pragma unroll
    for (int i = 0; i < RW; ++i) { const int r = r0 + i;
        const float rs3 = 1.0f / sqrtf(sum16(ssp[i]) * (1.0f / DM) + EPS), ir2 = 1.0f / r2v[i];
        f32x4* orow = (f32x4*)(outp + OFF_Y + (size_t)team_row(tt, r) * DM) + lane;
#pragma unroll
        for (int j = 0; j < 4; ++j) { const u32x2 xx = xv[i][j], yy = y[i][j]; f32x4 x;
            x.x = bf_lo(xx.x) * ir2 + bf_lo(yy.x) * rs3 * g3[j].x; x.y = bf_hi(xx.x) * ir2 + bf_hi(yy.x) * rs3 * g3[j].y; x.z = bf_lo(xx.y) * ir2 + bf_lo(yy.y) * rs3 * g3[j].z; x.w = bf_hi(xx.y) * ir2 + bf_hi(yy.y) * rs3 * g3[j].w;
            orow[64 * j] = x; } }
}
#define PHASE_BEGIN() ArgP ap = get_args(); unsigned char* ws = ap->ws; unsigned char* tws = ws + WS_TEAM + (size_t)team * TEAM_BYTES; const int tid = opaque_tid(), lane = tid & 63, wave = __builtin_amdgcn_readfirstlane(tid >> 6); (void)lane; (void)wave; (void)ws; (void)tws
__global__ void __launch_bounds__(512, 2) fwd_megakernel(Args a_unused) {
    extern __shared__ __attribute__((aligned(16))) unsigned char lds_raw[];
    LAS unsigned char* lds = (LAS unsigned char*)lds_raw;
    cg::grid_group grid = cg::this_grid();
    const int bid = blockIdx.x;
    const int team = (bid & 7) >> 2, tl = ((bid >> 3) << 2) | (bid & 3);
    constexpr int G = 128;
    volatile LAS unsigned* MISC = (volatile LAS unsigned*)(lds + MISC_OFF);
    if (threadIdx.x < 16) MISC[threadIdx.x] = 0u;
    __syncthreads();
    const XcdBarrier bar = xcd_barrier_post((unsigned*)(get_args()->ws + WS_CTL) + CW_BAR + team * XCD_BAR_WORDS, MISC, TEAM_WGS);
    const XcdBarrier gbar = xcd_barrier_post((unsigned*)(get_args()->ws + WS_CTL) + CW_BAR + 2 * XCD_BAR_WORDS, MISC + 2, 256u);
#define TEAM_BAR() xcd_barrier(bar)

    { PHASE_BEGIN(); p0_weights<0>(ap, lds, tid, wave, lane, bid * 8 + wave, gridDim.x * 8); p0_xn(ap, 0, bid * 8 + wave, gridDim.x * 8, lane); }
    if (get_args()->ws == nullptr) grid.sync();
    xcd_barrier(gbar);
    if (team == 1) { { PHASE_BEGIN(); p0_xn(ap, 1, tl * 8 + wave, G * 8, lane); } TEAM_BAR(); }

    {
        PHASE_BEGIN();
        pg8::Gemm g{(const bf16_t*)(tws + T_XB), (const bf16_t*)(ws + WS_WIN), TROWS, DIN, DM}; pg8::StaticOrder S; S.init(128 + nsp_of(team), DIN, DM, G, tl, 0);
        pg8::EpiZ E{tws, (const float*)(ws + WS_LB), lds + pg8::EPI_STG_OFF};
        pg8::gemm_phase<pg8::EpiZ, pg8::StaticOrder, true, true>(lds, g, S, E);
        if (team == 0 && tl >= P1_TAIL_UNITS) p0_weights<1>(ap, lds, tid, wave, lane, (tl - P1_TAIL_UNITS) * 8 + wave, (G - P1_TAIL_UNITS) * 8);
    }
    TEAM_BAR();
    if (team == 0 && tl == 0 && threadIdx.x == 0) __hip_atomic_store((unsigned*)(get_args()->ws + WS_CTL) + CW_WFLAG, 1u, __ATOMIC_RELEASE, __HIP_MEMORY_SCOPE_AGENT);

    const int seq = team * 16 + (tl >> 3), seg = tl & 7;
    {
        PHASE_BEGIN();
        HgrnIO io{(const unsigned*)(tws + T_Q), (const unsigned*)(tws + T_V), (const unsigned*)(tws + T_SG), (const unsigned*)(tws + T_LOGF), (bf16_t*)(tws + T_A), ap->in[I_GHG]};
        if (seg < 7) {
            f32x4 S[8]; float ldacc[2] = {0.f, 0.f};
#pragma unroll
            for (int kt = 0; kt < 8; ++kt) S[kt] = (f32x4){0.f, 0.f, 0.f, 0.f};
            hgrn_local128(lds, io, ((seq >> 2) & 3) * SEQ + seg * 1024, 8, seq & 3, S, ldacc, wave, lane);
            float* sl = (float*)(ws + WS_SLOC) + (size_t)(seq * 8 + seg) * 16384;
#pragma unroll
            for (int kt = 0; kt < 8; ++kt)
#pragma unroll
                for (int r = 0; r < 4; ++r) sl[((wave * 8 + kt) * 4 + r) * 64 + lane] = S[kt][r];
            if (wave == 0) *(f32x2*)((float*)(ws + WS_LD) + (seq * 8 + seg) * 128 + 2 * lane) = (f32x2){ldacc[0], ldacc[1]};
        } else {
            if (team == 0)
            for (int i = 0; i < 4; ++i) {
                const int idx = (tl >> 3) * 4 + i, sb = idx >> 2, h = idx & 3;
                f32x4 S[8]; float ldacc[2] = {0.f, 0.f};
                state_load(ap->in[I_STATE] + (size_t)idx * 16384, S, wave, lane);
                hgrn_chunks<HM_SAMPLE, 32>(lds, io, MP / 2 + sb * DSEQ, 1, h, S, ldacc, tid, wave, lane);
                state_store(ap->out + OFF_HS + (size_t)idx * 16384, S, wave, lane);
            }
        }
        pool_phase(lds, ap, MISC, team, tl, tid, wave, lane);
    }
    TEAM_BAR();

    {
        PHASE_BEGIN();
        HgrnIO io{(const unsigned*)(tws + T_Q), (const unsigned*)(tws + T_V), (const unsigned*)(tws + T_SG), (const unsigned*)(tws + T_LOGF), (bf16_t*)(tws + T_A), ap->in[I_GHG]};
        f32x4 S[8]; float ldacc[2] = {0.f, 0.f};
#pragma unroll
        for (int kt = 0; kt < 8; ++kt) S[kt] = (f32x4){0.f, 0.f, 0.f, 0.f};
        if (seg > 0) {
            LAS float* DECS = (LAS float*)(lds + H_DECS);
            for (int i = tid; i < seg * 128; i += 512) DECS[i] = fexp2(((const float*)(ws + WS_LD))[seq * 8 * 128 + i]);
            __syncthreads();
            const int g4 = lane >> 4;
            const float* slb = (const float*)(ws + WS_SLOC) + (size_t)(seq * 8) * 16384;
            int i = 0;
            for (; i + 1 < seg; i += 2) {
                f32x4 l0[8], l1[8];
#pragma unroll
                for (int kt = 0; kt < 8; ++kt)
#pragma unroll
                    for (int r = 0; r < 4; ++r) { l0[kt][r] = slb[(size_t)i * 16384 + ((wave * 8 + kt) * 4 + r) * 64 + lane]; l1[kt][r] = slb[(size_t)(i + 1) * 16384 + ((wave * 8 + kt) * 4 + r) * 64 + lane]; }
#pragma unroll
                for (int kt = 0; kt < 8; ++kt) { const f32x4 d0 = *(const LAS f32x4*)(DECS + i * 128 + 16 * kt + 4 * g4), d1 = *(const LAS f32x4*)(DECS + (i + 1) * 128 + 16 * kt + 4 * g4);
                    S[kt] = (S[kt] * d0 + l0[kt]) * d1 + l1[kt]; }
            }
            if (i < seg) {
                const float* sl = slb + (size_t)i * 16384;
#pragma unroll
                for (int kt = 0; kt < 8; ++kt) { const f32x4 dv = *(const LAS f32x4*)(DECS + i * 128 + 16 * kt + 4 * g4);
#pragma unroll
                    for (int r = 0; r < 4; ++r) S[kt][r] = S[kt][r] * dv[r] + sl[((wave * 8 + kt) * 4 + r) * 64 + lane]; }
            }
        }
        hgrn_chunks<HM_FINAL, 64>(lds, io, ((seq >> 2) & 3) * SEQ + seg * 1024, 16, seq & 3, S, ldacc, tid, wave, lane);
        if (seg == 7) state_store(ap->out + OFF_HP + (size_t)seq * 16384, S, wave, lane);
    }
    TEAM_BAR();

    {
        PHASE_BEGIN();
        pg8::Gemm g{(const bf16_t*)(tws + T_A), (const bf16_t*)(ws + WS_WOUT), TROWS, DM, DM}; pg8::StaticOrder S; S.init(128, DM, DM, G, tl, 4, nsp_of(team));
        pg8::EpiRow E{(bf16_t*)(tws + T_C), (float*)(tws + T_SS), (float*)(tws + T_SLAB), lds + pg8::EPI_STG_OFF};
        pg8::gemm_phase<pg8::EpiRow, pg8::StaticOrder, true, true>(lds, g, S, E);
    }
    TEAM_BAR();

    {
        PHASE_BEGIN();
        const int gw = tl * 8 + wave, NGW = G * 8;
        f32x4 g1[4], ig0[4];
#pragma unroll
        for (int j = 0; j < 4; ++j) { g1[j] = ((const f32x4*)ap->in[I_GPOST] + lane)[64 * j]; const f32x4 g0 = ((const f32x4*)ap->in[I_GPRE] + lane)[64 * j]; ig0[j] = (f32x4){1.0f / g0.x, 1.0f / g0.y, 1.0f / g0.z, 1.0f / g0.w}; }
        const bf16_t* YM = (const bf16_t*)(tws + T_C); const bf16_t* XN = (const bf16_t*)(tws + T_XB); bf16_t* X1 = (bf16_t*)(tws + T_X1); const float* SS = (const float*)(tws + T_SS);
        const float* RS0 = (const float*)(tws + T_RS0); float* RS2 = (float*)(tws + T_RS2);
        if (gw < 256 * nsp_of(team)) {
            const int r = MP / 2 + gw; const float* sl = (const float*)(tws + T_SLAB) + ((size_t)(gw >> 8) * 4 * 256 + (gw & 255)) * DM;
            const u32x2* xr = (const u32x2*)(XN + (size_t)r * DM) + lane; const float ir0 = 1.0f / RS0[r];
            f32x4 ym[4], v[4]; float q1 = 0.f;
#pragma unroll
            for (int j = 0; j < 4; ++j) { ym[j] = ((const f32x4*)sl + lane)[64 * j];
#pragma unroll
                for (int ks = 1; ks < 4; ++ks) ym[j] += ((const f32x4*)(sl + (size_t)ks * 256 * DM) + lane)[64 * j];
                const u32x2 xx = xr[64 * j]; v[j] = (f32x4){bf_lo(xx.x), bf_hi(xx.x), bf_lo(xx.y), bf_hi(xx.y)} * ig0[j] * ir0;
                q1 += (ym[j].x * ym[j].x + ym[j].y * ym[j].y) + (ym[j].z * ym[j].z + ym[j].w * ym[j].w); }
            const float rs1 = 1.0f / sqrtf(wave_sum(q1) * (1.0f / DM) + EPS); float q = 0.f;
#pragma unroll
            for (int j = 0; j < 4; ++j) { v[j] += ym[j] * rs1 * g1[j]; q += (v[j].x * v[j].x + v[j].y * v[j].y) + (v[j].z * v[j].z + v[j].w * v[j].w); }
            const float rs2 = 1.0f / sqrtf(wave_sum(q) * (1.0f / DM) + EPS);
            if (lane == 0) RS2[r] = rs2;
            u32x2* xrow = (u32x2*)(X1 + (size_t)r * DM) + lane;
#pragma unroll
            for (int j = 0; j < 4; ++j) { u32x2 xw; xw.x = cvt_pk_bf16(v[j].x * rs2, v[j].y * rs2); xw.y = cvt_pk_bf16(v[j].z * rs2, v[j].w * rs2); xrow[64 * j] = xw; }
        }
        for (int r0 = gw * RW; r0 < MP / 2; r0 += NGW * RW) {
            u32x2 xv[RW][4], y[RW][4]; float ssp[RW], ir0[RW];
            { const f32x4 sv = *(const f32x4*)(SS + (size_t)(r0 >> 4) * 256 + (lane & 15) * 16 + (r0 & 15)); ssp[0] = sv[0]; ssp[1] = sv[1]; ssp[2] = sv[2]; ssp[3] = sv[3]; }
#pragma unroll
            for (int i = 0; i < RW; ++i) { const int r = r0 + i; const u32x2* xr = (const u32x2*)(XN + (size_t)r * DM) + lane; const u32x2* yr = (const u32x2*)(YM + (size_t)r * DM) + lane;
                ir0[i] = RS0[r];
#pragma unroll
                for (int j = 0; j < 4; ++j) { xv[i][j] = xr[64 * j]; y[i][j] = yr[64 * j]; } }
#pragma unroll
            for (int i = 0; i < RW; ++i) { const int r = r0 + i;
                const float rs1 = 1.0f / sqrtf(sum16(ssp[i]) * (1.0f / DM) + EPS), irs = 1.0f / ir0[i]; float q = 0.f; f32x4 v[4];
#pragma unroll
                for (int j = 0; j < 4; ++j) { const u32x2 xx = xv[i][j], yy = y[i][j];
                    v[j].x = bf_lo(xx.x) * ig0[j].x * irs + bf_lo(yy.x) * rs1 * g1[j].x; v[j].y = bf_hi(xx.x) * ig0[j].y * irs + bf_hi(yy.x) * rs1 * g1[j].y;
                    v[j].z = bf_lo(xx.y) * ig0[j].z * irs + bf_lo(yy.y) * rs1 * g1[j].z; v[j].w = bf_hi(xx.y) * ig0[j].w * irs + bf_hi(yy.y) * rs1 * g1[j].w;
                    q += (v[j].x * v[j].x + v[j].y * v[j].y) + (v[j].z * v[j].z + v[j].w * v[j].w); }
                const float rs2 = 1.0f / sqrtf(wave_sum(q) * (1.0f / DM) + EPS);
                if (lane == 0) RS2[r] = rs2;
                u32x2* xrow = (u32x2*)(X1 + (size_t)r * DM) + lane;
#pragma unroll
                for (int j = 0; j < 4; ++j) { u32x2 xw; xw.x = cvt_pk_bf16(v[j].x * rs2, v[j].y * rs2); xw.y = cvt_pk_bf16(v[j].z * rs2, v[j].w * rs2); xrow[64 * j] = xw; } }
        }
    }
    TEAM_BAR();

    {
        PHASE_BEGIN();
        if (team == 1) {
            if (tid == 0) { const unsigned* wf = (const unsigned*)(ws + WS_CTL) + CW_WFLAG; unsigned sp = 0;
                while (!__hip_atomic_load(wf, __ATOMIC_RELAXED, __HIP_MEMORY_SCOPE_AGENT) && ++sp < (1u << 22)) __builtin_amdgcn_s_sleep(8);
                __builtin_amdgcn_fence(__ATOMIC_ACQUIRE, "agent"); }
            __syncthreads();
        }
        pg8::Gemm g{(const bf16_t*)(tws + T_X1), (const bf16_t*)(ws + WS_WGU), TROWS, NGU, DM}; pg8::StaticOrder S; S.init(128 + nsp_of(team), NGU, DM, G, tl, 0);
        pg8::EpiAct E{(bf16_t*)(tws + T_ACT)};
        pg8::gemm_phase<pg8::EpiAct, pg8::StaticOrder, true, true>(lds, g, S, E);
    }
    TEAM_BAR();

    {
        PHASE_BEGIN();
        pg8::Gemm g{(const bf16_t*)(tws + T_ACT), (const bf16_t*)(ws + WS_WD), TROWS, DM, DFF}; pg8::StaticOrder S; S.init(128, DM, DFF, G, tl, 11, nsp_of(team));
        pg8::EpiRow E{(bf16_t*)(tws + T_C), (float*)(tws + T_SS), (float*)(tws + T_SLAB5), lds + pg8::EPI_STG_OFF};
        pg8::gemm_phase<pg8::EpiRow, pg8::StaticOrder, true, true, true>(lds, g, S, E);
    }
    TEAM_BAR();

    {
        PHASE_BEGIN();
        const int gw = tl * 8 + wave, NGW = G * 8;
        f32x4 g3[4];
#pragma unroll
        for (int j = 0; j < 4; ++j) g3[j] = ((const f32x4*)ap->in[I_GPOSTF] + lane)[64 * j];
        const bf16_t* FB = (const bf16_t*)(tws + T_C); const bf16_t* X1 = (const bf16_t*)(tws + T_X1); const float* SS = (const float*)(tws + T_SS); const float* RS2 = (const float*)(tws + T_RS2); float* outp = ap->out;
        if (gw < 256 * nsp_of(team)) {
            const int r = MP / 2 + gw; const float* sl = (const float*)(tws + T_SLAB5) + ((size_t)(gw >> 8) * 11 * 256 + (gw & 255)) * DM;
            const u32x2* xr = (const u32x2*)(X1 + (size_t)r * DM) + lane;
            f32x4 fm[4]; float q1 = 0.f;
#pragma unroll
            for (int j = 0; j < 4; ++j) { fm[j] = ((const f32x4*)sl + lane)[64 * j];
#pragma unroll
                for (int ks = 1; ks < 11; ++ks) fm[j] += ((const f32x4*)(sl + (size_t)ks * 256 * DM) + lane)[64 * j];
                q1 += (fm[j].x * fm[j].x + fm[j].y * fm[j].y) + (fm[j].z * fm[j].z + fm[j].w * fm[j].w); }
            const float rs3 = 1.0f / sqrtf(wave_sum(q1) * (1.0f / DM) + EPS), ir2 = 1.0f / RS2[r];
            f32x4* orow = (f32x4*)(outp + OFF_Y + (size_t)team_row(team, r) * DM) + lane;
#pragma unroll
            for (int j = 0; j < 4; ++j) { const u32x2 xx = xr[64 * j]; f32x4 x;
                x.x = bf_lo(xx.x) * ir2 + fm[j].x * rs3 * g3[j].x; x.y = bf_hi(xx.x) * ir2 + fm[j].y * rs3 * g3[j].y; x.z = bf_lo(xx.y) * ir2 + fm[j].z * rs3 * g3[j].z; x.w = bf_hi(xx.y) * ir2 + fm[j].w * rs3 * g3[j].w;
                orow[64 * j] = x; }
        }
        unsigned* ctlw = (unsigned*)(ws + WS_CTL);
        if (tl == 0 && tid == 0) __hip_atomic_store(ctlw + CW_FLAG + 64 * team, 1u, __ATOMIC_RELAXED, __HIP_MEMORY_SCOPE_AGENT);
        ROWQ_BEGIN(ctlw + CW_ROWQ + 64 * team)
            p5b_rows(tws, team, r0, outp, g3, lane);
        ROWQ_END()
        {
            const int ot = team ^ 1;
            if (tid == 0) { unsigned sp = 0, ok = 0;
                for (;;) { ok = __hip_atomic_load(ctlw + CW_FLAG + 64 * ot, __ATOMIC_RELAXED, __HIP_MEMORY_SCOPE_AGENT); if (ok || ++sp > (1u << 16)) break; __builtin_amdgcn_s_sleep(8); }
                __builtin_amdgcn_fence(__ATOMIC_ACQUIRE, "agent"); asm volatile("s_waitcnt vmcnt(0)" ::: "memory");
                MISC[9] = ok; }
            __syncthreads();
            if (MISC[9]) {
                unsigned char* otw = ws + WS_TEAM + (size_t)ot * TEAM_BYTES;
                ROWQ_BEGIN(ctlw + CW_ROWQ + 64 * ot)
                    p5b_rows(otw, ot, r0, outp, g3, lane);
                ROWQ_END()
            }
        }
    }
}

extern "C" void kernel_launch(void* const* d_in, const int* in_sizes, int n_in, void* d_out, int out_size, void* d_ws, size_t ws_size, hipStream_t stream) {
    static int grid = 0;
    if (grid == 0) {
        if (n_in != 17 || in_sizes[0] != MP * DM || ws_size < WS_END) { fprintf(stderr, "kernel_launch: unexpected shapes (n_in %d, in0 %d, ws %zu); nothing launched\n", n_in, n_in > 0 ? in_sizes[0] : -1, ws_size); grid = -1; return; }
        int dev = 0, cus = 0, per_cu = 0;
        hipGetDevice(&dev);
        hipDeviceGetAttribute(&cus, hipDeviceAttributeMultiprocessorCount, dev);
        if (hipFuncSetAttribute((const void*)fwd_megakernel, hipFuncAttributeMaxDynamicSharedMemorySize, LDS_BYTES) != hipSuccess) { fprintf(stderr, "kernel_launch: hipFuncSetAttribute failed\n"); grid = -1; return; }
        hipOccupancyMaxActiveBlocksPerMultiprocessor(&per_cu, (const void*)fwd_megakernel, 512, LDS_BYTES);
        if (per_cu < 1) { fprintf(stderr, "kernel_launch: occupancy query says %d blocks per CU\n", per_cu); per_cu = 1; }
        (void)hipGetLastError();
        grid = cus;
        if (grid != 256) fprintf(stderr, "kernel_launch: %d CUs; this kernel is laid out for 256\n", grid);
        if (grid > 256) grid = 256;
    }
    if (grid < 0) return;
    if (hipMemsetAsync((char*)d_ws + WS_CTL, 0, CTL_ZERO_BYTES, stream) != hipSuccess) { fprintf(stderr, "kernel_launch: memset failed\n"); return; }
    Args a{};
    for (int i = 0; i < 17; ++i) a.in[i] = (const float*)d_in[i];
    a.out = (float*)d_out; a.ws = (unsigned char*)d_ws;
    void* args[] = {&a};
    hipError_t e = hipLaunchCooperativeKernel((const void*)fwd_megakernel, dim3(grid), dim3(512), args, LDS_BYTES, stream);
    if (e != hipSuccess) fprintf(stderr, "cooperative launch failed: %s (grid %d)\n", hipGetErrorString(e), grid);
}
```

Baseline: 1.705 ms.

## Micro-optimize GEMM scheduler, epilogues, accumulator init and HGRN state passes

After: 1.672 ms. No clear change (-1.9%).

```diff
diff --git a/kernel.hip b/kernel.hip
--- a/kernel.hip
+++ b/kernel.hip
@@ -78,18 +78,23 @@
 __host__ __device__ __forceinline__ int perm32(int rho) { const int n = rho >> 4, i = rho & 15; return 8 * (i >> 2) + 4 * n + (i & 3); }
 struct Unit { int pm, pn, kt0, nkt, slab; };
 struct Gemm { const bf16_t* A; const bf16_t* Bt; int M, N, K; };
+template <int NN, int NSL>
 struct StaticOrder {
-    int nM, nN, nwg, G, c, nsl, nkt, nsp;
-    __host__ __device__ void init(int nM_, int N, int K, int G_, int c_, int nsl_, int nsp_ = 0) { nM = nM_; nN = N / BM; nwg = nM * nN; G = G_; c = c_; nsl = nsl_; nkt = K / BK; nsp = nsp_; }
+    static constexpr int nN = NN, nsl = NSL;
+    int nM, nwg, G, c, nkt, nsp;
+    __host__ __device__ void init(int nM_, int N, int K, int G_, int c_, int nsl_, int nsp_ = 0) { nM = nM_; nwg = nM * nN; G = G_; c = c_; nkt = K / BK; nsp = nsp_; (void)N; (void)nsl_; }
     __host__ __device__ bool next(int i, Unit& u) const {
         const long L = (long)i * G + c;
-        if (L >= nwg) { int s = (int)(L - nwg); if (s >= nsp * nsl * nN) return false;
-            const int sp = s / (nsl * nN); s -= sp * nsl * nN;
-            u.pm = 128 + sp; u.pn = s % nN; u.kt0 = 4 * (s / nN); u.nkt = 4; u.slab = 1 + sp * nsl + s / nN; return true; }
+        if (L >= nwg) {
+            if constexpr (NSL == 0) return false;
+            else { int s = (int)(L - nwg); if (s >= nsp * nsl * nN) return false;
+                const int sp = s / (nsl * nN); s -= sp * nsl * nN;
+                u.pm = 128 + sp; u.pn = s % nN; u.kt0 = 4 * (s / nN); u.nkt = 4; u.slab = 1 + sp * nsl + s / nN; return true; } }
         int wgid = (int)L; { const int q = nwg / NXT, r = nwg % NXT, xcd = wgid % NXT, off = wgid / NXT; wgid = (xcd < r ? xcd * (q + 1) : r * (q + 1) + (xcd - r) * q) + off; }
-        const int nig = WGM * nN, gid = wgid / nig, fm = gid * WGM, gsz = (nM - fm) < WGM ? (nM - fm) : WGM;
-        u.pm = fm + ((wgid % nig) % gsz);
-        u.pn = (wgid % nig) / gsz; u.kt0 = 0; u.nkt = nkt; u.slab = 0; return true;
+        constexpr int nig = WGM * nN; const int gid = wgid / nig, fm = gid * WGM, rem = wgid - gid * nig;
+        if (nM - fm >= WGM) { u.pm = fm + (rem % WGM); u.pn = rem / WGM; }
+        else { const int gsz = nM - fm; u.pm = fm + (rem % gsz); u.pn = rem / gsz; }
+        u.kt0 = 0; u.nkt = nkt; u.slab = 0; return true;
     }
     __device__ __forceinline__ void a_ready(const Unit&) const {}
     __device__ __forceinline__ void done(const Unit&) const {}
@@ -129,8 +134,11 @@
 #pragma unroll
                         for (int n = 0; n < 2; ++n)
 #pragma unroll
-                            for (int e = 0; e < 4; ++e) { const float z = acc[ai][bj][m][n][e], lb = lbv[bj][n][e], s = fsigmoid(z), oml = 1.0f - lb;
-                                lf[n][e] = flog2(lb + oml * s); }
+                            for (int h = 0; h < 2; ++h) {
+                                const f32x2 z = (f32x2){acc[ai][bj][m][n][2 * h], acc[ai][bj][m][n][2 * h + 1]}, lb = (f32x2){lbv[bj][n][2 * h], lbv[bj][n][2 * h + 1]};
+                                const f32x2 t = z * (f32x2){-LOG2E, -LOG2E}, d = (f32x2){fexp2(t.x), fexp2(t.y)} + (f32x2){1.0f, 1.0f};
+                                const f32x2 sg = (f32x2){frcp(d.x), frcp(d.y)}, fg = ((f32x2){1.0f, 1.0f} - lb) * sg + lb;
+                                lf[n][2 * h] = flog2(fg.x); lf[n][2 * h + 1] = flog2(fg.y); }
                         lw[bj].x = pk_f16(lf[0][0], lf[0][1]); lw[bj].y = pk_f16(lf[0][2], lf[0][3]); lw[bj].z = pk_f16(lf[1][0], lf[1][1]); lw[bj].w = pk_f16(lf[1][2], lf[1][3]); }
                     store_lines16(T, lw[0], lw[1], LOGF + ro, 512, fr, fq);
                     asm volatile("" ::: "memory"); }
@@ -146,7 +154,12 @@
                     for (int bj = 0; bj < 2; ++bj) { f32x4 v0 = acc[ai][bj][m][0], v1 = acc[ai][bj][m][1];
                         if (act) {
 #pragma unroll
-                            for (int e = 0; e < 4; ++e) { v0[e] = fsilu(v0[e]); v1[e] = fsilu(v1[e]); } }
+                            for (int h = 0; h < 2; ++h) {
+                                const f32x2 za = (f32x2){v0[2 * h], v0[2 * h + 1]}, zb = (f32x2){v1[2 * h], v1[2 * h + 1]};
+                                const f32x2 ta = za * (f32x2){-LOG2E, -LOG2E}, tb = zb * (f32x2){-LOG2E, -LOG2E};
+                                const f32x2 da = (f32x2){fexp2(ta.x), fexp2(ta.y)} + (f32x2){1.0f, 1.0f}, db = (f32x2){fexp2(tb.x), fexp2(tb.y)} + (f32x2){1.0f, 1.0f};
+                                const f32x2 ra = za * (f32x2){frcp(da.x), frcp(da.y)}, rb = zb * (f32x2){frcp(db.x), frcp(db.y)};
+                                v0[2 * h] = ra.x; v0[2 * h + 1] = ra.y; v1[2 * h] = rb.x; v1[2 * h + 1] = rb.y; } }
                         w[bj].x = cvt_pk_bf16(v0[0], v0[1]); w[bj].y = cvt_pk_bf16(v0[2], v0[3]); w[bj].z = cvt_pk_bf16(v1[0], v1[1]); w[bj].w = cvt_pk_bf16(v1[2], v1[3]); }
                     store_lines16(T, w[0], w[1], O + ro, 512, fr, fq);
                     asm volatile("" ::: "memory"); }
@@ -166,9 +179,13 @@
                 unsigned char* p = (unsigned char*)ACT + ((size_t)(u.pm * 2 + ai) * (DFF / 64) + kt) * 16384 + ((wr * 4 + m) * 2 + (wc & 1)) * 1024 + inb;
                 f32x4 a0, a1;
 #pragma unroll
-                for (int e = 0; e < 4; ++e) {
-                    a0[e] = (acc[ai][0][m][0][e] * acc[ai][1][m][0][e]) * frcp(1.0f + fexp2(acc[ai][0][m][0][e]));
-                    a1[e] = (acc[ai][0][m][1][e] * acc[ai][1][m][1][e]) * frcp(1.0f + fexp2(acc[ai][0][m][1][e])); }
+                for (int n = 0; n < 2; ++n)
+#pragma unroll
+                    for (int h = 0; h < 2; ++h) {
+                        const f32x2 gg = (f32x2){acc[ai][0][m][n][2 * h], acc[ai][0][m][n][2 * h + 1]}, uu = (f32x2){acc[ai][1][m][n][2 * h], acc[ai][1][m][n][2 * h + 1]};
+                        const f32x2 pr = gg * uu, dd = (f32x2){fexp2(gg.x), fexp2(gg.y)} + (f32x2){1.0f, 1.0f};
+                        const f32x2 rr = pr * (f32x2){frcp(dd.x), frcp(dd.y)};
+                        if (n == 0) { a0[2 * h] = rr.x; a0[2 * h + 1] = rr.y; } else { a1[2 * h] = rr.x; a1[2 * h + 1] = rr.y; } }
                 u32x4 w; w.x = cvt_pk_bf16(a0[0], a0[1]); w.y = cvt_pk_bf16(a0[2], a0[3]); w.z = cvt_pk_bf16(a1[0], a1[1]); w.w = cvt_pk_bf16(a1[2], a1[3]);
                 *(u32x4*)p = w; }
     }
@@ -190,17 +207,26 @@
         }
         PG8_LAS unsigned char* T = stg + (wr * 4 + wc) * EPI_STG_WAVE;
         const int rowg = u.pm * BM + wr * 64, colw = u.pn * BM + wc * 64;
+        float sq[2][4];
 #pragma unroll
         for (int ai = 0; ai < 2; ++ai)
 #pragma unroll
-            for (int m = 0; m < 4; ++m) { const int row = rowg + ai * HALF + m * 16; float s = 0.f; u32x4 w[2];
+            for (int m = 0; m < 4; ++m) { const int row = rowg + ai * HALF + m * 16; f32x2 s2 = (f32x2){0.f, 0.f}; u32x4 w[2];
 #pragma unroll
                 for (int bj = 0; bj < 2; ++bj) { const f32x4 v0 = acc[ai][bj][m][0], v1 = acc[ai][bj][m][1];
-                    s += (v0[0] * v0[0] + v0[1] * v0[1]) + (v0[2] * v0[2] + v0[3] * v0[3]) + (v1[0] * v1[0] + v1[1] * v1[1]) + (v1[2] * v1[2] + v1[3] * v1[3]);
+                    const f32x2 p0 = (f32x2){v0[0], v0[1]}, p1 = (f32x2){v0[2], v0[3]}, p2 = (f32x2){v1[0], v1[1]}, p3 = (f32x2){v1[2], v1[3]};
+                    s2 += p0 * p0; s2 += p1 * p1; s2 += p2 * p2; s2 += p3 * p3;
                     w[bj].x = cvt_pk_bf16(v0[0], v0[1]); w[bj].y = cvt_pk_bf16(v0[2], v0[3]); w[bj].z = cvt_pk_bf16(v1[0], v1[1]); w[bj].w = cvt_pk_bf16(v1[2], v1[3]); }
                 store_lines16(T, w[0], w[1], O + (size_t)row * DM + colw, DM, fr, fq);
-                s += __shfl_xor(s, 16); s += __shfl_xor(s, 32);
-                if (fq == 0) SS[(size_t)(row >> 4) * 256 + (u.pn * 4 + wc) * 16 + fr] = s; }
+                sq[ai][m] = s2.x + s2.y; }
+        const bool hi2 = (fq & 2) != 0, hi1 = (fq & 1) != 0;
+        float u4[4];
+#pragma unroll
+        for (int i = 0; i < 4; ++i) { const float keep = hi2 ? sq[1][i] : sq[0][i], send = hi2 ? sq[0][i] : sq[1][i]; u4[i] = keep + __shfl_xor(send, 32); }
+#pragma unroll
+        for (int j = 0; j < 2; ++j) { const float keep = hi1 ? u4[2 + j] : u4[j], send = hi1 ? u4[j] : u4[2 + j]; const float tot = keep + __shfl_xor(send, 16);
+            const int row = rowg + (fq >> 1) * HALF + (2 * (fq & 1) + j) * 16;
+            SS[(size_t)(row >> 4) * 256 + (u.pn * 4 + wc) * 16 + fr] = tot; }
     }
 };
 
@@ -227,6 +253,9 @@
 #define PG8_LDB(dst, b, h) do { _Pragma("unroll") for (int n = 0; n < 2; ++n) _Pragma("unroll") for (int k = 0; k < 2; ++k) dst[n][k] = *(const PG8_LAS bf16x8*)(lds + PG8_SB(b, h) + boff + n * 2048 + k * 1024); } while (0)
 #define PG8_MMA(ai, bj, At, Bt) do { __builtin_amdgcn_s_setprio(1); _Pragma("unroll") for (int m = 0; m < 4; ++m) _Pragma("unroll") for (int n = 0; n < 2; ++n) _Pragma("unroll") for (int k = 0; k < 2; ++k) \
         acc[ai][bj][m][n] = __builtin_amdgcn_mfma_f32_16x16x32_bf16(Bt[n][k], At[m][k], acc[ai][bj][m][n], 0, 0, 0); __builtin_amdgcn_s_setprio(0); } while (0)
+#define PG8_MMAZ(ai, bj, At, Bt) do { __builtin_amdgcn_s_setprio(1); _Pragma("unroll") for (int m = 0; m < 4; ++m) _Pragma("unroll") for (int n = 0; n < 2; ++n) { \
+        acc[ai][bj][m][n] = __builtin_amdgcn_mfma_f32_16x16x32_bf16(Bt[n][0], At[m][0], (f32x4){0.f, 0.f, 0.f, 0.f}, 0, 0, 0); \
+        acc[ai][bj][m][n] = __builtin_amdgcn_mfma_f32_16x16x32_bf16(Bt[n][1], At[m][1], acc[ai][bj][m][n], 0, 0, 0); } __builtin_amdgcn_s_setprio(0); } while (0)
 #define PG8_WAIT_V(n) asm volatile("s_waitcnt vmcnt(" #n ")" ::: "memory")
 #define PG8_WAIT_L(n) asm volatile("s_waitcnt lgkmcnt(" #n ")" ::: "memory")
 #define PG8_BAR __builtin_amdgcn_s_barrier()
@@ -234,14 +263,6 @@
     Unit cur, nxt; int ui = 0;
     if (!S.next(0, cur)) return;
     f32x4 acc[2][2][4][2];
-#pragma unroll
-    for (int a = 0; a < 2; ++a)
-#pragma unroll
-        for (int b = 0; b < 2; ++b)
-#pragma unroll
-            for (int m = 0; m < 4; ++m)
-#pragma unroll
-                for (int n = 0; n < 2; ++n) acc[a][b][m][n] = (f32x4){0.f, 0.f, 0.f, 0.f};
     bf16x8 At[4][2], B0[2][2], B1[2][2];
     const char* cA = (const char*)g.A + (size_t)cur.pm * tstep + (size_t)cur.kt0 * kstep; const char* cB = (const char*)g.Bt + (size_t)cur.pn * tstepB + (size_t)cur.kt0 * kstepB;
     S.a_ready(cur);
@@ -262,51 +283,29 @@
         const bool has_next = S.next(ui + 1, nxt);
         const char* nA = has_next ? (const char*)g.A + (size_t)nxt.pm * tstep + (size_t)nxt.kt0 * kstep : cA; const char* nB = has_next ? (const char*)g.Bt + (size_t)nxt.pn * tstepB + (size_t)nxt.kt0 * kstepB : cB;
         const int nt = cur.nkt;
-        for (int t = 0; t < nt; t += 2) {
-            const bool last = (t == nt - 2);
-            const char* a1 = cA + (size_t)(t + 1) * kstep;
-            const char* a2 = last ? nA : cA + (size_t)(t + 2) * kstep; const char* b2 = last ? nB : cB + (size_t)(t + 2) * kstepB;
-            const char* a3 = a2 + kstep; const char* b3 = b2 + kstepB;
-            if (last && has_next) S.a_ready(nxt);
-            if constexpr (SP2) {
-            PG8_LDB(B0, 0, 0); PG8_LDB(B1, 0, 1); PG8_SCHED; PG8_LDA(At, 0, 0); PG8_STAGE(PG8_SA(1, 1), a1 + hstep, voffA);
-            PG8_WAIT_V(8); PG8_WAIT_L(0); PG8_BAR; PG8_MMA(0, 0, At, B0); PG8_MMA(0, 1, At, B1); PG8_BAR; PG8_SCHED;
-            PG8_LDA(At, 0, 1); PG8_STAGE(PG8_SB(0, 0), b2, voffB); PG8_STAGE(PG8_SB(0, 1), b2 + qstep, voffB); PG8_STAGE(PG8_SA(0, 0), a2, voffA);
-            PG8_WAIT_V(8); PG8_WAIT_L(0); PG8_BAR; PG8_MMA(1, 0, At, B0); PG8_MMA(1, 1, At, B1); PG8_BAR; PG8_SCHED;
-            PG8_LDB(B0, 1, 0); PG8_LDB(B1, 1, 1); PG8_SCHED; PG8_LDA(At, 1, 0); PG8_STAGE(PG8_SA(0, 1), a2 + hstep, voffA);
-            PG8_WAIT_V(8); PG8_WAIT_L(0); PG8_BAR; PG8_MMA(0, 0, At, B0); PG8_MMA(0, 1, At, B1); PG8_BAR; PG8_SCHED;
-            PG8_LDA(At, 1, 1); PG8_STAGE(PG8_SB(1, 0), b3, voffB); PG8_STAGE(PG8_SB(1, 1), b3 + qstep, voffB); PG8_STAGE(PG8_SA(1, 0), a3, voffA);
-            PG8_WAIT_V(8); PG8_WAIT_L(0); PG8_BAR; PG8_MMA(1, 0, At, B0); PG8_MMA(1, 1, At, B1); PG8_BAR; PG8_SCHED;
-            } else {
-            PG8_LDB(B0, 0, 0); PG8_SCHED; PG8_LDA(At, 0, 0); PG8_STAGE(PG8_SA(1, 1), a1 + hstep, voffA);
-            PG8_WAIT_L(8); PG8_BAR; PG8_WAIT_L(0); PG8_MMA(0, 0, At, B0); PG8_BAR; PG8_SCHED;
-            PG8_LDB(B1, 0, 1); PG8_STAGE(PG8_SB(0, 0), b2, voffB);
-            PG8_BAR; PG8_WAIT_L(0); PG8_MMA(0, 1, At, B1); PG8_BAR;
-            PG8_LDA(At, 0, 1); PG8_STAGE(PG8_SA(0, 0), a2, voffA);
-            PG8_BAR; PG8_WAIT_L(0); PG8_MMA(1, 0, At, B0); PG8_BAR; PG8_SCHED;
-            PG8_STAGE(PG8_SB(0, 1), b2 + qstep, voffB);
-            PG8_WAIT_V(6); PG8_BAR; PG8_MMA(1, 1, At, B1); PG8_BAR;
-            PG8_LDB(B0, 1, 0); PG8_SCHED; PG8_LDA(At, 1, 0); PG8_STAGE(PG8_SA(0, 1), a2 + hstep, voffA);
-            PG8_WAIT_L(8); PG8_BAR; PG8_WAIT_L(0); PG8_MMA(0, 0, At, B0); PG8_BAR; PG8_SCHED;
-            PG8_LDB(B1, 1, 1); PG8_STAGE(PG8_SB(1, 0), b3, voffB);
-            PG8_BAR; PG8_WAIT_L(0); PG8_MMA(0, 1, At, B1); PG8_BAR;
-            PG8_LDA(At, 1, 1); PG8_STAGE(PG8_SA(1, 0), a3, voffA);
-            PG8_BAR; PG8_WAIT_L(0); PG8_MMA(1, 0, At, B0); PG8_BAR; PG8_SCHED;
-            PG8_STAGE(PG8_SB(1, 1), b3 + qstep, voffB);
-            PG8_WAIT_V(6); PG8_BAR; PG8_MMA(1, 1, At, B1); PG8_BAR;
-            }
-        }
+        static_assert(SP2, "only the SP2 super-phase schedule is kept");
+#define PG8_KBODY(M01) { \
+            const bool last = (t == nt - 2); \
+            const char* a1 = cA + (size_t)(t + 1) * kstep; \
+            const char* a2 = last ? nA : cA + (size_t)(t + 2) * kstep; const char* b2 = last ? nB : cB + (size_t)(t + 2) * kstepB; \
+            const char* a3 = a2 + kstep; const char* b3 = b2 + kstepB; \
+            if (last && has_next) S.a_ready(nxt); \
+            PG8_LDB(B0, 0, 0); PG8_LDB(B1, 0, 1); PG8_SCHED; PG8_LDA(At, 0, 0); PG8_STAGE(PG8_SA(1, 1), a1 + hstep, voffA); \
+            PG8_WAIT_V(8); PG8_WAIT_L(0); PG8_BAR; M01(0, 0, At, B0); M01(0, 1, At, B1); PG8_BAR; PG8_SCHED; \
+            PG8_LDA(At, 0, 1); PG8_STAGE(PG8_SB(0, 0), b2, voffB); PG8_STAGE(PG8_SB(0, 1), b2 + qstep, voffB); PG8_STAGE(PG8_SA(0, 0), a2, voffA); \
+            PG8_WAIT_V(8); PG8_WAIT_L(0); PG8_BAR; M01(1, 0, At, B0); M01(1, 1, At, B1); PG8_BAR; PG8_SCHED; \
+            PG8_LDB(B0, 1, 0); PG8_LDB(B1, 1, 1); PG8_SCHED; PG8_LDA(At, 1, 0); PG8_STAGE(PG8_SA(0, 1), a2 + hstep, voffA); \
+            PG8_WAIT_V(8); PG8_WAIT_L(0); PG8_BAR; PG8_MMA(0, 0, At, B0); PG8_MMA(0, 1, At, B1); PG8_BAR; PG8_SCHED; \
+            PG8_LDA(At, 1, 1); PG8_STAGE(PG8_SB(1, 0), b3, voffB); PG8_STAGE(PG8_SB(1, 1), b3 + qstep, voffB); PG8_STAGE(PG8_SA(1, 0), a3, voffA); \
+            PG8_WAIT_V(8); PG8_WAIT_L(0); PG8_BAR; PG8_MMA(1, 0, At, B0); PG8_MMA(1, 1, At, B1); PG8_BAR; PG8_SCHED; }
+        { const int t = 0; PG8_KBODY(PG8_MMAZ) }
+        for (int t = 2; t < nt; t += 2) PG8_KBODY(PG8_MMA)
+#undef PG8_KBODY
         if constexpr (ALIGN_EPI) { if (wr == 0) PG8_BAR; }
-        if constexpr (!Epi::AFTER_DRAIN) { E(acc, cur, wr, wc, fr, fq); S.done(cur); }
+        asm volatile("" : "+s"(cur.pm), "+s"(cur.pn), "+s"(cur.slab));
+        if constexpr (!Epi::AFTER_DRAIN) { int efr = fr, efq = fq; asm volatile("" : "+v"(efr), "+v"(efq));
+            E(acc, cur, wr, wc, efr, efq); S.done(cur); }
         if (!has_next) break;
-#pragma unroll
-        for (int a = 0; a < 2; ++a)
-#pragma unroll
-            for (int b = 0; b < 2; ++b)
-#pragma unroll
-                for (int m = 0; m < 4; ++m)
-#pragma unroll
-                    for (int n = 0; n < 2; ++n) acc[a][b][m][n] = (f32x4){0.f, 0.f, 0.f, 0.f};
         cur = nxt; cA = nA; cB = nB; ++ui;
         if constexpr (ALIGN_EPI) { if (wr == 1) PG8_BAR; }
     }
@@ -319,6 +318,7 @@
 #undef PG8_LDA
 #undef PG8_LDB
 #undef PG8_MMA
+#undef PG8_MMAZ
 #undef PG8_WAIT_V
 #undef PG8_WAIT_L
 #undef PG8_BAR
@@ -338,14 +338,16 @@
 
 constexpr int LDS_BYTES = 151552;
 
+__device__ __forceinline__ void transpose_load(f32x4 (&v)[8], const float* W, int N, int item, int lane) {
+    const int nblk = N / 32, kb = item / nblk, nb = item % nblk, k0 = 64 * kb, n0 = 32 * nb, rr = lane >> 3, cc = lane & 7;
+#pragma unroll
+    for (int i = 0; i < 8; ++i) v[i] = *(const f32x4*)(W + (size_t)(k0 + 8 * i + rr) * N + n0 + 4 * cc);
+}
 template <int MODE>
-__device__ __forceinline__ void transpose_item(const float* W, int K, int N, bf16_t* WT, LAS float* scr, int item, int lane, const float* gk = nullptr) {
+__device__ __forceinline__ void transpose_finish(const f32x4 (&v)[8], int K, int N, bf16_t* WT, LAS float* scr, int item, int lane, const float* gk = nullptr) {
     const int nblk = N / 32, kb = item / nblk, nb = item % nblk, k0 = 64 * kb, n0 = 32 * nb;
     {
         const int rr = lane >> 3, cc = lane & 7;
-        f32x4 v[8];
-#pragma unroll
-        for (int i = 0; i < 8; ++i) v[i] = *(const f32x4*)(W + (size_t)(k0 + 8 * i + rr) * N + n0 + 4 * cc);
 #pragma unroll
         for (int i = 0; i < 8; ++i) { const int kk = 8 * i + rr; const float gs = (gk ? gk[k0 + kk] : 1.0f) * (MODE == 1 ? -LOG2E : (MODE == 2 ? -LN2 : 1.0f));
             scr[kk * 33 + 4 * cc + 0] = v[i].x * gs; scr[kk * 33 + 4 * cc + 1] = v[i].y * gs; scr[kk * 33 + 4 * cc + 2] = v[i].z * gs; scr[kk * 33 + 4 * cc + 3] = v[i].w * gs; }
@@ -366,6 +368,10 @@
         }
     }
     asm volatile("s_waitcnt lgkmcnt(0)" ::: "memory");
+}
+template <int MODE>
+__device__ __forceinline__ void transpose_item(const float* W, int K, int N, bf16_t* WT, LAS float* scr, int item, int lane, const float* gk = nullptr) {
+    f32x4 v[8]; transpose_load(v, W, N, item, lane); transpose_finish<MODE>(v, K, N, WT, scr, item, lane, gk);
 }
 __device__ __forceinline__ const float* xrow_ptr(const float* xp, const float* xs, int m) { return m < MP ? xp + (size_t)m * DM : xs + (size_t)(m - MP) * DM; }
 
@@ -391,12 +397,21 @@
         }
     } else {
         constexpr int NITEMS = 2 * I_G + I_D;
-        for (int it = gw; it < NITEMS; it += NGW) {
-            int r = it;
-            if (r < I_G) { transpose_item<1>(ap->in[I_WG], DM, DFF, (bf16_t*)(ws + WS_WGU), scr, r, lane, ap->in[I_GPFFN]); continue; } r -= I_G;
-            if (r < I_G) { transpose_item<2>(ap->in[I_WU], DM, DFF, (bf16_t*)(ws + WS_WGU), scr, r, lane, ap->in[I_GPFFN]); continue; } r -= I_G;
-            transpose_item<0>(ap->in[I_WD], DFF, DM, (bf16_t*)(ws + WS_WD), scr, r, lane);
-        }
+#define FW_LOAD(v, it_) do { int r = (it_); if (r < I_G) transpose_load(v, ap->in[I_WG], DFF, r, lane); else if (r < 2 * I_G) transpose_load(v, ap->in[I_WU], DFF, r - I_G, lane); else transpose_load(v, ap->in[I_WD], DM, r - 2 * I_G, lane); } while (0)
+#define FW_FIN(v, it_) do { int r = (it_); if (r < I_G) transpose_finish<1>(v, DM, DFF, (bf16_t*)(ws + WS_WGU), scr, r, lane, ap->in[I_GPFFN]); \
+            else if (r < 2 * I_G) transpose_finish<2>(v, DM, DFF, (bf16_t*)(ws + WS_WGU), scr, r - I_G, lane, ap->in[I_GPFFN]); \
+            else transpose_finish<0>(v, DFF, DM, (bf16_t*)(ws + WS_WD), scr, r - 2 * I_G, lane); } while (0)
+        f32x4 va[8], vb[8];
+        int it = gw;
+        if (it < NITEMS) FW_LOAD(va, it);
+        for (; it < NITEMS; it += 2 * NGW) {
+            const bool hb = it + NGW < NITEMS;
+            if (hb) FW_LOAD(vb, it + NGW);
+            FW_FIN(va, it);
+            if (hb) { if (it + 2 * NGW < NITEMS) FW_LOAD(va, it + 2 * NGW); FW_FIN(vb, it + NGW); }
+        }
+#undef FW_LOAD
+#undef FW_FIN
     }
 }
 constexpr int RW = 4;
@@ -815,11 +830,16 @@
     LAS bf16_t* WP = (LAS bf16_t*)(lds + PL_WP); LAS bf16_t* DT = (LAS bf16_t*)(lds + PL_DT);
     const int fr = lane & 15, g4 = lane >> 4;
     int g = tl & 3, loaded = -1, tries = 0, slot = 0;
+    unsigned nxt = 0u;
+    if (tid == 0) nxt = __hip_atomic_fetch_add(ctl + CW_POOL * (1 + 4 * team + g), 1u, __ATOMIC_RELAXED, __HIP_MEMORY_SCOPE_AGENT);
     while (tries < 4) {
-        if (tid == 0) MISC[4 + slot] = __hip_atomic_fetch_add(ctl + CW_POOL * (1 + 4 * team + g), 1u, __ATOMIC_RELAXED, __HIP_MEMORY_SCOPE_AGENT);
-        __syncthreads();
+        if (tid == 0) MISC[4 + slot] = nxt;
+        LDS_BAR();
         const int it = (int)MISC[4 + slot]; slot ^= 1;
-        if (it >= 128 + nsp_of(team)) { g = (g + 1) & 3; ++tries; continue; }
+        if (it >= 128 + nsp_of(team)) { g = (g + 1) & 3; ++tries;
+            if (tid == 0 && tries < 4) nxt = __hip_atomic_fetch_add(ctl + CW_POOL * (1 + 4 * team + g), 1u, __ATOMIC_RELAXED, __HIP_MEMORY_SCOPE_AGENT);
+            continue; }
+        if (tid == 0) nxt = __hip_atomic_fetch_add(ctl + CW_POOL * (1 + 4 * team + g), 1u, __ATOMIC_RELAXED, __HIP_MEMORY_SCOPE_AGENT);
         if (loaded != g) {
             for (int i = tid; i < 128 * 16; i += 512) { const int r = i >> 4, c = i & 15; *(LAS u32x4*)(WP + r * 136 + 8 * c) = *(const u32x4*)(WPT + (size_t)g * 16384 + r * 128 + 8 * c); }
             loaded = g;
@@ -974,9 +994,9 @@
 
     {
         PHASE_BEGIN();
-        pg8::Gemm g{(const bf16_t*)(tws + T_XB), (const bf16_t*)(ws + WS_WIN), TROWS, DIN, DM}; pg8::StaticOrder S; S.init(128 + nsp_of(team), DIN, DM, G, tl, 0);
+        pg8::Gemm g{(const bf16_t*)(tws + T_XB), (const bf16_t*)(ws + WS_WIN), TROWS, DIN, DM}; pg8::StaticOrder<DIN / 256, 0> S; S.init(128 + nsp_of(team), DIN, DM, G, tl, 0);
         pg8::EpiZ E{tws, (const float*)(ws + WS_LB), lds + pg8::EPI_STG_OFF};
-        pg8::gemm_phase<pg8::EpiZ, pg8::StaticOrder, true, true>(lds, g, S, E);
+        pg8::gemm_phase<pg8::EpiZ, pg8::StaticOrder<DIN / 256, 0>, true, true>(lds, g, S, E);
         if (team == 0 && tl >= P1_TAIL_UNITS) p0_weights<1>(ap, lds, tid, wave, lane, (tl - P1_TAIL_UNITS) * 8 + wave, (G - P1_TAIL_UNITS) * 8);
     }
     TEAM_BAR();
@@ -993,19 +1013,15 @@
             hgrn_local128(lds, io, ((seq >> 2) & 3) * SEQ + seg * 1024, 8, seq & 3, S, ldacc, wave, lane);
             float* sl = (float*)(ws + WS_SLOC) + (size_t)(seq * 8 + seg) * 16384;
 #pragma unroll
-            for (int kt = 0; kt < 8; ++kt)
-#pragma unroll
-                for (int r = 0; r < 4; ++r) sl[((wave * 8 + kt) * 4 + r) * 64 + lane] = S[kt][r];
+            for (int kt = 0; kt < 8; ++kt) *(f32x4*)(sl + ((wave * 8 + kt) * 64 + lane) * 4) = S[kt];
             if (wave == 0) *(f32x2*)((float*)(ws + WS_LD) + (seq * 8 + seg) * 128 + 2 * lane) = (f32x2){ldacc[0], ldacc[1]};
-        } else {
-            if (team == 0)
-            for (int i = 0; i < 4; ++i) {
-                const int idx = (tl >> 3) * 4 + i, sb = idx >> 2, h = idx & 3;
-                f32x4 S[8]; float ldacc[2] = {0.f, 0.f};
-                state_load(ap->in[I_STATE] + (size_t)idx * 16384, S, wave, lane);
-                hgrn_chunks<HM_SAMPLE, 32>(lds, io, MP / 2 + sb * DSEQ, 1, h, S, ldacc, tid, wave, lane);
-                state_store(ap->out + OFF_HS + (size_t)idx * 16384, S, wave, lane);
-            }
+        }
+        if (team == 0 && (tl & 1) == 0) {
+            const int idx = tl >> 1, sb = idx >> 2, h = idx & 3;
+            f32x4 S[8]; float ldacc[2] = {0.f, 0.f};
+            state_load(ap->in[I_STATE] + (size_t)idx * 16384, S, wave, lane);
+            hgrn_chunks<HM_SAMPLE, 32>(lds, io, MP / 2 + sb * DSEQ, 1, h, S, ldacc, tid, wave, lane);
+            state_store(ap->out + OFF_HS + (size_t)idx * 16384, S, wave, lane);
         }
         pool_phase(lds, ap, MISC, team, tl, tid, wave, lane);
     }
@@ -1023,23 +1039,31 @@
             __syncthreads();
             const int g4 = lane >> 4;
             const float* slb = (const float*)(ws + WS_SLOC) + (size_t)(seq * 8) * 16384;
+            const f32x4* sv = (const f32x4*)slb + (wave * 8) * 64 + lane;
             int i = 0;
+            for (; i + 3 < seg; i += 4) {
+                f32x4 l0[8], l1[8], l2[8], l3[8];
+#pragma unroll
+                for (int kt = 0; kt < 8; ++kt) { l0[kt] = sv[(size_t)i * 4096 + kt * 64]; l1[kt] = sv[(size_t)(i + 1) * 4096 + kt * 64]; l2[kt] = sv[(size_t)(i + 2) * 4096 + kt * 64]; l3[kt] = sv[(size_t)(i + 3) * 4096 + kt * 64]; }
+#pragma unroll
+                for (int kt = 0; kt < 8; ++kt) { const LAS float* dp = DECS + i * 128 + 16 * kt + 4 * g4;
+                    const f32x4 d0 = *(const LAS f32x4*)dp, d1 = *(const LAS f32x4*)(dp + 128), d2 = *(const LAS f32x4*)(dp + 256), d3 = *(const LAS f32x4*)(dp + 384);
+                    S[kt] = (((S[kt] * d0 + l0[kt]) * d1 + l1[kt]) * d2 + l2[kt]) * d3 + l3[kt]; }
+            }
             for (; i + 1 < seg; i += 2) {
                 f32x4 l0[8], l1[8];
 #pragma unroll
-                for (int kt = 0; kt < 8; ++kt)
-#pragma unroll
-                    for (int r = 0; r < 4; ++r) { l0[kt][r] = slb[(size_t)i * 16384 + ((wave * 8 + kt) * 4 + r) * 64 + lane]; l1[kt][r] = slb[(size_t)(i + 1) * 16384 + ((wave * 8 + kt) * 4 + r) * 64 + lane]; }
+                for (int kt = 0; kt < 8; ++kt) { l0[kt] = sv[(size_t)i * 4096 + kt * 64]; l1[kt] = sv[(size_t)(i + 1) * 4096 + kt * 64]; }
 #pragma unroll
                 for (int kt = 0; kt < 8; ++kt) { const f32x4 d0 = *(const LAS f32x4*)(DECS + i * 128 + 16 * kt + 4 * g4), d1 = *(const LAS f32x4*)(DECS + (i + 1) * 128 + 16 * kt + 4 * g4);
                     S[kt] = (S[kt] * d0 + l0[kt]) * d1 + l1[kt]; }
             }
             if (i < seg) {
-                const float* sl = slb + (size_t)i * 16384;
-#pragma unroll
-                for (int kt = 0; kt < 8; ++kt) { const f32x4 dv = *(const LAS f32x4*)(DECS + i * 128 + 16 * kt + 4 * g4);
-#pragma unroll
-                    for (int r = 0; r < 4; ++r) S[kt][r] = S[kt][r] * dv[r] + sl[((wave * 8 + kt) * 4 + r) * 64 + lane]; }
+                f32x4 l0[8];
+#pragma unroll
+                for (int kt = 0; kt < 8; ++kt) l0[kt] = sv[(size_t)i * 4096 + kt * 64];
+#pragma unroll
+                for (int kt = 0; kt < 8; ++kt) { const f32x4 dv = *(const LAS f32x4*)(DECS + i * 128 + 16 * kt + 4 * g4); S[kt] = S[kt] * dv + l0[kt]; }
             }
         }
         hgrn_chunks<HM_FINAL, 64>(lds, io, ((seq >> 2) & 3) * SEQ + seg * 1024, 16, seq & 3, S, ldacc, tid, wave, lane);
@@ -1049,9 +1073,9 @@
 
     {
         PHASE_BEGIN();
-        pg8::Gemm g{(const bf16_t*)(tws + T_A), (const bf16_t*)(ws + WS_WOUT), TROWS, DM, DM}; pg8::StaticOrder S; S.init(128, DM, DM, G, tl, 4, nsp_of(team));
+        pg8::Gemm g{(const bf16_t*)(tws + T_A), (const bf16_t*)(ws + WS_WOUT), TROWS, DM, DM}; pg8::StaticOrder<DM / 256, 4> S; S.init(128, DM, DM, G, tl, 4, nsp_of(team));
         pg8::EpiRow E{(bf16_t*)(tws + T_C), (float*)(tws + T_SS), (float*)(tws + T_SLAB), lds + pg8::EPI_STG_OFF};
-        pg8::gemm_phase<pg8::EpiRow, pg8::StaticOrder, true, true>(lds, g, S, E);
+        pg8::gemm_phase<pg8::EpiRow, pg8::StaticOrder<DM / 256, 4>, true, true>(lds, g, S, E);
     }
     TEAM_BAR();
 
@@ -1115,17 +1139,17 @@
                 __builtin_amdgcn_fence(__ATOMIC_ACQUIRE, "agent"); }
             __syncthreads();
         }
-        pg8::Gemm g{(const bf16_t*)(tws + T_X1), (const bf16_t*)(ws + WS_WGU), TROWS, NGU, DM}; pg8::StaticOrder S; S.init(128 + nsp_of(team), NGU, DM, G, tl, 0);
+        pg8::Gemm g{(const bf16_t*)(tws + T_X1), (const bf16_t*)(ws + WS_WGU), TROWS, NGU, DM}; pg8::StaticOrder<NGU / 256, 0> S; S.init(128 + nsp_of(team), NGU, DM, G, tl, 0);
         pg8::EpiAct E{(bf16_t*)(tws + T_ACT)};
-        pg8::gemm_phase<pg8::EpiAct, pg8::StaticOrder, true, true>(lds, g, S, E);
+        pg8::gemm_phase<pg8::EpiAct, pg8::StaticOrder<NGU / 256, 0>, true, true>(lds, g, S, E);
     }
     TEAM_BAR();
 
     {
         PHASE_BEGIN();
-        pg8::Gemm g{(const bf16_t*)(tws + T_ACT), (const bf16_t*)(ws + WS_WD), TROWS, DM, DFF}; pg8::StaticOrder S; S.init(128, DM, DFF, G, tl, 11, nsp_of(team));
+        pg8::Gemm g{(const bf16_t*)(tws + T_ACT), (const bf16_t*)(ws + WS_WD), TROWS, DM, DFF}; pg8::StaticOrder<DM / 256, 11> S; S.init(128, DM, DFF, G, tl, 11, nsp_of(team));
         pg8::EpiRow E{(bf16_t*)(tws + T_C), (float*)(tws + T_SS), (float*)(tws + T_SLAB5), lds + pg8::EPI_STG_OFF};
-        pg8::gemm_phase<pg8::EpiRow, pg8::StaticOrder, true, true, true>(lds, g, S, E);
+        pg8::gemm_phase<pg8::EpiRow, pg8::StaticOrder<DM / 256, 11>, true, true, true>(lds, g, S, E);
     }
     TEAM_BAR();
 
```
